# Optimization experiments

Measured on AMD Instinct MI355X. Metric: run time of the kernel, lower is better.

The kernel has to match this reference:

```python
"""Two consecutive layers of a bidirectional hybrid encoder trunk (Griffin-style parallel branches with learned gates).

Each layer:
  h = RMSNorm(x)
  one combined input projection h @ w_in -> [q | k | v | r | decay low-rank (fwd, bwd) | pool input | merge gates]
  branch A: bidirectional gated linear attention (GLA, chunked form), 4 heads; forward scan + backward scan with
            separate low-rank decay parameters, summed; per-head RMSNorm, swish output gate, projection to D_MODEL
  branch B: multi-scale centred pooling mixer (PoolFormer style), 4 channel groups with windows 2/4/8/16
            (cumulative-sum form, mean minus token), per-group linear map to D_MODEL/4 each, per-channel scale
  merge:    sigmoid(g_A) * y_A + sigmoid(g_B) * y_B, then one output projection, residual add
  h2 = RMSNorm(x); SwiGLU FFN; residual add
Final RMSNorm.

Inputs: x (BATCH, SEQ, D_MODEL) float32 plus per-layer parameters stacked on a leading DEPTH axis.
Output: (BATCH, SEQ, D_MODEL).
"""
import jax, jax.numpy as jnp
from jax import lax
import numpy as np

D_MODEL = 1024
BATCH = 2
SEQ = 16384
DEPTH = 2

GLA_HEADS = 4
GLA_KEY_DIM = D_MODEL // 2
GLA_VALUE_DIM = D_MODEL
GLA_HEAD_K = GLA_KEY_DIM // GLA_HEADS
GATE_RANK = 16
GATE_NORMALIZER = 16.0
CHUNK = 64
POOL_GROUPS = 4
POOL_WIDTH = D_MODEL // 2
POOL_GROUP_W = POOL_WIDTH // POOL_GROUPS
POOL_OUT_GROUP_W = D_MODEL // POOL_GROUPS
POOL_WINDOWS = (2, 4, 8, 16)
N_BRANCHES = 2
D_FF = -(-8 * D_MODEL // (3 * 256)) * 256
IN_WIDTH = 2 * GLA_KEY_DIM + 2 * GLA_VALUE_DIM + 2 * GATE_RANK + POOL_WIDTH + N_BRANCHES * D_MODEL
EPS = 1e-6


def rmsnorm(x, g):
    xf = x.astype(jnp.float32)
    y = xf * lax.rsqrt(jnp.mean(xf * xf, axis=-1, keepdims=True) + EPS)
    return (y * g.astype(jnp.float32)).astype(x.dtype)


def gla_chunked(q, k, v, log_a, include_diag):
    """Gated linear attention, one direction, chunked form.
    S_t = diag(alpha_t) S_{t-1} + k_t^T v_t ; o_t = q_t S_t (include_diag) or q_t diag(alpha_t) S_{t-1} (strict).
    q, k, log_a: (B, H, L, DK); v: (B, H, L, DV). Returns (B, H, L, DV) float32."""
    bsz, heads, length, dk = q.shape
    dv = v.shape[-1]
    n = length // CHUNK
    q = q.reshape(bsz, heads, n, CHUNK, dk).astype(jnp.float32)
    k = k.reshape(bsz, heads, n, CHUNK, dk).astype(jnp.float32)
    v = v.reshape(bsz, heads, n, CHUNK, dv).astype(jnp.float32)
    b = jnp.cumsum(log_a.reshape(bsz, heads, n, CHUNK, dk).astype(jnp.float32), axis=3)
    b_last = b[:, :, :, -1:, :]
    q_e = q * jnp.exp(b)
    k_e = k * jnp.exp(-b)
    k_d = k * jnp.exp(b_last - b)
    mask = jnp.tril(jnp.ones((CHUNK, CHUNK), dtype=bool), 0 if include_diag else -1)
    scores = jnp.einsum('bhncd,bhnsd->bhncs', q_e, k_e)
    scores = jnp.where(mask, scores, 0.0)
    o_intra = jnp.einsum('bhncs,bhnse->bhnce', scores, v)
    kv = jnp.einsum('bhnsd,bhnse->bhnde', k_d, v)
    decay = jnp.exp(b_last[:, :, :, 0, :])

    def step(state, inp):
        kv_n, dec_n = inp
        return dec_n[..., None] * state + kv_n, state

    s0 = jnp.zeros((bsz, heads, dk, dv), jnp.float32)
    _, s_in = lax.scan(step, s0, (jnp.moveaxis(kv, 2, 0), jnp.moveaxis(decay, 2, 0)))
    s_in = jnp.moveaxis(s_in, 0, 2)
    o_inter = jnp.einsum('bhncd,bhnde->bhnce', q_e, s_in)
    return (o_intra + o_inter).reshape(bsz, heads, length, dv)


def to_heads(t, heads):
    bsz, length, width = t.shape
    return t.reshape(bsz, length, heads, width // heads).transpose(0, 2, 1, 3)


def multiscale_pool(u):
    """Centred mean over windows 2/4/8/16 per channel group (valid positions only) minus the token.
    u: (B, L, POOL_WIDTH) -> (B, L, POOL_GROUPS, POOL_GROUP_W) float32."""
    bsz, length, _ = u.shape
    ug = u.reshape(bsz, length, POOL_GROUPS, POOL_GROUP_W).astype(jnp.float32)
    cs = jnp.concatenate([jnp.zeros((bsz, 1, POOL_GROUPS, POOL_GROUP_W), jnp.float32),
                          jnp.cumsum(ug, axis=1)], axis=1)
    pos = jnp.arange(length)[:, None]
    win = jnp.array(POOL_WINDOWS, dtype=jnp.int32)[None, :]
    lo = jnp.clip(pos - win // 2, 0, length)
    hi = jnp.clip(pos + win - win // 2, 0, length)
    gi = jnp.arange(POOL_GROUPS)[None, :]
    window_sum = cs[:, hi, gi] - cs[:, lo, gi]
    count = (hi - lo).astype(jnp.float32)[None, :, :, None]
    return window_sum / count - ug


def setup_inputs(seed: int = 0) -> dict:
    key = jax.random.key(seed)
    ks = jax.random.split(key, 16)

    def nrm(k, shape, scale):
        return jax.random.normal(k, shape, jnp.float32) * scale

    return {
        'x': nrm(ks[0], (BATCH, SEQ, D_MODEL), 1.0),
        'norm_mix': 1.0 + nrm(ks[1], (DEPTH, D_MODEL), 0.05),
        'w_in': nrm(ks[2], (DEPTH, D_MODEL, IN_WIDTH), D_MODEL ** -0.5),
        'w_decay_up_fwd': nrm(ks[3], (DEPTH, GATE_RANK, GLA_KEY_DIM), GATE_RANK ** -0.5),
        'b_decay_fwd': nrm(ks[4], (DEPTH, GLA_KEY_DIM), 0.1),
        'w_decay_up_bwd': nrm(ks[5], (DEPTH, GATE_RANK, GLA_KEY_DIM), GATE_RANK ** -0.5),
        'b_decay_bwd': nrm(ks[6], (DEPTH, GLA_KEY_DIM), 0.1),
        'gla_norm': 1.0 + nrm(ks[7], (DEPTH, GLA_VALUE_DIM), 0.05),
        'w_branch_gla': nrm(ks[8], (DEPTH, GLA_VALUE_DIM, D_MODEL), GLA_VALUE_DIM ** -0.5),
        'w_pool_group': nrm(ks[9], (DEPTH, POOL_GROUPS, POOL_GROUP_W, POOL_OUT_GROUP_W), POOL_GROUP_W ** -0.5),
        'pool_scale': 1.0 + nrm(ks[10], (DEPTH, D_MODEL), 0.05),
        'w_out': nrm(ks[11], (DEPTH, D_MODEL, D_MODEL), D_MODEL ** -0.5),
        'norm_ffn': 1.0 + nrm(ks[12], (DEPTH, D_MODEL), 0.05),
        'w_ffn_in': nrm(ks[13], (DEPTH, D_MODEL, 2 * D_FF), D_MODEL ** -0.5),
        'w_ffn_out': nrm(ks[14], (DEPTH, D_FF, D_MODEL), D_FF ** -0.5),
        'norm_final': 1.0 + nrm(ks[15], (D_MODEL,), 0.05),
    }


def reference(x, norm_mix, w_in, w_decay_up_fwd, b_decay_fwd, w_decay_up_bwd, b_decay_bwd,
              gla_norm, w_branch_gla, w_pool_group, pool_scale, w_out, norm_ffn,
              w_ffn_in, w_ffn_out, norm_final):
    bsz, length, _ = x.shape
    split_sizes = [GLA_KEY_DIM, GLA_KEY_DIM, GLA_VALUE_DIM, GLA_VALUE_DIM, GATE_RANK, GATE_RANK,
                   POOL_WIDTH, D_MODEL, D_MODEL]
    split_points = [int(p) for p in np.cumsum(split_sizes)[:-1]]
    for l in range(DEPTH):
        h = rmsnorm(x, norm_mix[l])
        proj = h @ w_in[l]
        q, k, v, r, lr_f, lr_b, u, g_a, g_b = jnp.split(proj, split_points, axis=-1)

        log_a_f = jax.nn.log_sigmoid((lr_f @ w_decay_up_fwd[l] + b_decay_fwd[l]).astype(jnp.float32)) / GATE_NORMALIZER
        log_a_b = jax.nn.log_sigmoid((lr_b @ w_decay_up_bwd[l] + b_decay_bwd[l]).astype(jnp.float32)) / GATE_NORMALIZER
        qh = to_heads(q, GLA_HEADS) * (GLA_HEAD_K ** -0.5)
        kh = to_heads(k, GLA_HEADS)
        vh = to_heads(v, GLA_HEADS)
        af = to_heads(log_a_f, GLA_HEADS)
        ab = to_heads(log_a_b, GLA_HEADS)
        o_fwd = gla_chunked(qh, kh, vh, af, include_diag=True)
        o_bwd = jnp.flip(gla_chunked(jnp.flip(qh, 2), jnp.flip(kh, 2), jnp.flip(vh, 2), jnp.flip(ab, 2),
                                     include_diag=False), 2)
        o = o_fwd + o_bwd
        o = o * lax.rsqrt(jnp.mean(o * o, axis=-1, keepdims=True) + EPS)
        o = o.transpose(0, 2, 1, 3).reshape(bsz, length, GLA_VALUE_DIM) * gla_norm[l].astype(jnp.float32)
        o = (o * jax.nn.silu(r.astype(jnp.float32))).astype(x.dtype)
        y_a = o @ w_branch_gla[l]

        pooled = multiscale_pool(u)
        y_b = jnp.einsum('blgc,gcd->blgd', pooled, w_pool_group[l]).reshape(bsz, length, D_MODEL)
        y_b = (y_b * pool_scale[l]).astype(x.dtype)

        merged = jax.nn.sigmoid(g_a) * y_a + jax.nn.sigmoid(g_b) * y_b
        x = x + merged @ w_out[l]

        h2 = rmsnorm(x, norm_ffn[l])
        gate, up = jnp.split(h2 @ w_ffn_in[l], 2, axis=-1)
        x = x + (jax.nn.silu(gate) * up) @ w_ffn_out[l]
    return rmsnorm(x, norm_final)
```

## Files before the change

kernel.hip:

```cpp
#include <hip/hip_runtime.h>
#include <hip/hip_cooperative_groups.h>
namespace cg = cooperative_groups;

#ifndef MK_SINGLE_LAUNCH
#define MK_SINGLE_LAUNCH 1
#endif

#define LAS __attribute__((address_space(3)))
typedef unsigned short bf16_t;
typedef short bf16x8 __attribute__((ext_vector_type(8)));
typedef float f32x4 __attribute__((ext_vector_type(4)));
typedef unsigned u32x4 __attribute__((ext_vector_type(4)));
typedef unsigned u32x2 __attribute__((ext_vector_type(2)));

constexpr int T_TOK = 32768, SEQL = 16384, DM = 1024, PW = 3584, NA = 3840, NB = 2048, DFF = 2816, INW = 5664;
constexpr int LDS_BYTES = 155136;

constexpr size_t SZ_WA = (size_t)NA * 1024 * 2, SZ_WB = (size_t)NB * 1024 * 2, SZ_WGA = (size_t)1024 * 1024 * 2, SZ_WPOOL = (size_t)1024 * 512 * 2,
                 SZ_WOUT = (size_t)1024 * 1024 * 2, SZ_WF1 = (size_t)2 * DFF * 1024 * 2, SZ_WF2 = (size_t)1024 * DFF * 2;
constexpr size_t WO_A = 0, WO_B = WO_A + SZ_WA, WO_GA = WO_B + SZ_WB, WO_POOL = WO_GA + SZ_WGA, WO_OUT = WO_POOL + SZ_WPOOL, WO_F1 = WO_OUT + SZ_WOUT,
                 WO_F2 = WO_F1 + SZ_WF1, SZ_WLAYER = WO_F2 + SZ_WF2;
constexpr size_t OFF_W = 0;
constexpr size_t OFF_XB = OFF_W + 2 * SZ_WLAYER;
constexpr size_t OFF_PROJ = OFF_XB + (size_t)T_TOK * 1024 * 2;
constexpr size_t OFF_LR = OFF_PROJ + (size_t)T_TOK * PW * 2;
constexpr size_t OFF_E = OFF_LR + (size_t)T_TOK * 32 * 4;
constexpr size_t OFF_DLOG = OFF_E + (size_t)16 * 32 * 32768 * 4;
constexpr size_t OFF_O = OFF_DLOG + (size_t)16 * 32 * 128 * 4;
constexpr size_t OFF_SSQ = OFF_O + (size_t)T_TOK * 1024 * 2;
constexpr size_t OFF_BAR = OFF_SSQ + (size_t)T_TOK * 16 * 4;
constexpr size_t OFF_RS = OFF_BAR + 128 * 256;
constexpr size_t WS_NEEDED = OFF_RS + (size_t)T_TOK * 4;

struct Params {
    const float* x_in; const float* norm_mix; const float* w_in; const float* wdu_f; const float* bd_f; const float* wdu_b; const float* bd_b;
    const float* gla_norm; const float* w_ga; const float* w_pool; const float* pool_scale; const float* w_out; const float* norm_ffn;
    const float* w_f1; const float* w_f2; const float* norm_final;
    float* xf; char* ws;
    int phase_lo, phase_hi;
};

typedef float f32x2 __attribute__((ext_vector_type(2)));
typedef __bf16 bf16x2_t __attribute__((ext_vector_type(2)));
__device__ __forceinline__ unsigned cvt_pk_bf16(float lo, float hi) { const f32x2 v = {lo, hi}; const bf16x2_t b = __builtin_convertvector(v, bf16x2_t); return __builtin_bit_cast(unsigned, b); }
__device__ __forceinline__ float bf2f(unsigned short b) { return __uint_as_float(((unsigned)b) << 16); }
__device__ __forceinline__ float bflo(unsigned w) { return __uint_as_float(w << 16); }
__device__ __forceinline__ float bfhi(unsigned w) { return __uint_as_float(w & 0xffff0000u); }
__device__ __forceinline__ unsigned short f2bf(float f) { return (unsigned short)(cvt_pk_bf16(f, 0.f) & 0xffffu); }
__device__ __forceinline__ float sigmoidf_(float x) { return __builtin_amdgcn_rcpf(1.f + __expf(-x)); }

namespace pg8 {
constexpr int BM = 256, BK = 64, HALF = 128, HTB = HALF * BK * 2, STAGE_BYTES = 8 * HTB, NXCD = 8, WGM = 8;
__device__ __forceinline__ int lds_byte(int r, int c) { const int st = (r >> 4) * 2 + (c >> 5), rr = r & 15, cc = c & 31, ob = rr * 64 + cc * 2; return st * 1024 + (ob ^ (((ob >> 9) & 1) << 5)); }
__device__ __forceinline__ void stage_rc(int b, int& R, int& C) { const int st = b / 1024, sb = b % 1024, swz = sb ^ (((sb >> 9) & 1) << 5); R = (st >> 1) * 16 + swz / 64; C = (st & 1) * 32 + (swz % 64) / 2; }
__device__ __forceinline__ int perm32(int rho) { const int n = rho >> 4, i = rho & 15; return 8 * (i >> 2) + 4 * n + (i & 3); }
struct Unit { int pm, pn; };
struct Gemm { const bf16_t* A; const bf16_t* Bt; int M, N, K, lda; };
struct StaticOrder {
    int nM, nN, nwg, G, c;
    __device__ void init(int M, int N, int G_, int c_) { nM = M / BM; nN = N / BM; nwg = nM * nN; G = G_; c = c_; }
    __device__ bool next(int i, Unit& u) const {
        const long L = (long)i * G + c; if (L >= nwg) return false;
        int wgid = (int)L; { const int q = nwg / NXCD, r = nwg % NXCD, xcd = wgid % NXCD, off = wgid / NXCD; wgid = (xcd < r ? xcd * (q + 1) : r * (q + 1) + (xcd - r) * q) + off; }
        const int nig = WGM * nN, gid = wgid / nig, fm = gid * WGM, gsz = (nM - fm) < WGM ? (nM - fm) : WGM;
        u.pm = fm + ((wgid % nig) % gsz); u.pn = (wgid % nig) / gsz; return true;
    }
};

template <class Epi, int APN = 0, bool ALIGN_EPI = true, bool SP2 = true>
__device__ __forceinline__ void gemm_phase(LAS unsigned char* lds, const Gemm g, const StaticOrder& S, const Epi& E) {
    int tid = threadIdx.x; asm volatile("" : "+v"(tid));
    const int wid = __builtin_amdgcn_readfirstlane(tid >> 6), lane = tid & 63, wr = wid >> 2, wc = wid & 3, fr = lane & 15, fq = lane >> 4;
    int K = g.K; asm volatile("" : "+s"(K));
    const int nt = K / BK;
    unsigned voffA[2], voffB[2];
#pragma unroll
    for (int i = 0; i < 2; ++i) { int R, C; stage_rc(tid * 16 + i * 8192, R, C); const int Rb = Epi::PERM ? ((R & ~31) + perm32(R & 31)) : R;
        voffA[i] = (unsigned)(R * g.lda + C) * 2u; voffB[i] = (unsigned)(Rb * K + C) * 2u; }
    const size_t kstep = (size_t)(BK * 2);
    const size_t hstepA = (size_t)HALF * g.lda * 2, hstepB = (size_t)HALF * K * 2;
    const size_t tstepA = 2 * hstepA, tstepB = 2 * hstepB;
    const unsigned ldsw = (unsigned)wid * 1024u;
    const int aoff = lds_byte(wr * 64 + fr, fq * 8), boff = lds_byte(wc * 32 + fr, fq * 8);
#define PG8_SA(b, h) (((b) * 2 + (h)) * HTB)
#define PG8_SB(b, h) ((4 + (b) * 2 + (h)) * HTB)
#define PG8_STAGE(bufoff, gbase, voff) do { _Pragma("unroll") for (int _i = 0; _i < 2; ++_i) \
        __builtin_amdgcn_global_load_lds((const unsigned*)((const char*)(gbase) + (voff)[_i]), (LAS unsigned*)(lds + (bufoff) + ldsw + _i * 8192), 16, 0, 0); } while (0)
#define PG8_LDA(dst, b, h) do { _Pragma("unroll") for (int m = 0; m < 4; ++m) _Pragma("unroll") for (int k = 0; k < 2; ++k) dst[m][k] = *(const LAS bf16x8*)(lds + PG8_SA(b, h) + aoff + m * 2048 + k * 1024); } while (0)
#define PG8_LDB(dst, b, h) do { _Pragma("unroll") for (int n = 0; n < 2; ++n) _Pragma("unroll") for (int k = 0; k < 2; ++k) dst[n][k] = *(const LAS bf16x8*)(lds + PG8_SB(b, h) + boff + n * 2048 + k * 1024); } while (0)
#define PG8_MMA(ai, bj, At, Bt) do { __builtin_amdgcn_s_setprio(1); _Pragma("unroll") for (int m = 0; m < 4; ++m) _Pragma("unroll") for (int n = 0; n < 2; ++n) _Pragma("unroll") for (int k = 0; k < 2; ++k) \
        acc[ai][bj][m][n] = __builtin_amdgcn_mfma_f32_16x16x32_bf16(Bt[n][k], At[m][k], acc[ai][bj][m][n], 0, 0, 0); __builtin_amdgcn_s_setprio(0); } while (0)
#define PG8_WAIT_V(n) asm volatile("s_waitcnt vmcnt(" #n ")" ::: "memory")
#define PG8_WAIT_L(n) asm volatile("s_waitcnt lgkmcnt(" #n ")" ::: "memory")
#define PG8_BAR __builtin_amdgcn_s_barrier()
#define PG8_SCHED __builtin_amdgcn_sched_barrier(0)
    Unit cur, nxt; int ui = 0;
    if (!S.next(0, cur)) return;
    f32x4 acc[2][2][4][2];
#pragma unroll
    for (int a = 0; a < 2; ++a)
#pragma unroll
        for (int b = 0; b < 2; ++b)
#pragma unroll
            for (int m = 0; m < 4; ++m)
#pragma unroll
                for (int n = 0; n < 2; ++n) acc[a][b][m][n] = (f32x4){0.f, 0.f, 0.f, 0.f};
    bf16x8 At[4][2], B0[2][2], B1[2][2];
    const char* cA = (const char*)g.A + (size_t)cur.pm * tstepA + (size_t)cur.pn * APN; const char* cB = (const char*)g.Bt + (size_t)cur.pn * tstepB;
    if constexpr (SP2) {
        PG8_STAGE(PG8_SB(0, 0), cB, voffB); PG8_STAGE(PG8_SB(0, 1), cB + hstepB, voffB); PG8_STAGE(PG8_SA(0, 0), cA, voffA); PG8_STAGE(PG8_SA(0, 1), cA + hstepA, voffA);
        if (wr == 1) PG8_BAR;
        PG8_WAIT_V(2); PG8_BAR;
        PG8_STAGE(PG8_SB(1, 0), cB + kstep, voffB); PG8_STAGE(PG8_SA(1, 0), cA + kstep, voffA); PG8_STAGE(PG8_SB(1, 1), cB + hstepB + kstep, voffB);
        PG8_WAIT_V(6); PG8_BAR;
    } else {
        PG8_STAGE(PG8_SB(0, 0), cB, voffB); PG8_STAGE(PG8_SA(0, 0), cA, voffA); PG8_STAGE(PG8_SB(0, 1), cB + hstepB, voffB); PG8_STAGE(PG8_SA(0, 1), cA + hstepA, voffA);
        if (wr == 1) PG8_BAR;
        PG8_WAIT_V(4); PG8_BAR;
        PG8_STAGE(PG8_SB(1, 0), cB + kstep, voffB); PG8_STAGE(PG8_SA(1, 0), cA + kstep, voffA); PG8_STAGE(PG8_SB(1, 1), cB + hstepB + kstep, voffB);
        PG8_WAIT_V(6); PG8_BAR;
    }
    for (;;) {
        const bool has_next = S.next(ui + 1, nxt);
        const unsigned rsoff = (unsigned)STAGE_BYTES + (unsigned)(ui & 1) * 1024u;
        if constexpr (Epi::NEEDS_RS) { if (wid < 4) __builtin_amdgcn_global_load_lds((const unsigned*)(E.rsv + cur.pm * 256 + wid * 64 + lane), (LAS unsigned*)(lds + rsoff + wid * 256), 4, 0, 0); }
        const char* nA = has_next ? (const char*)g.A + (size_t)nxt.pm * tstepA + (size_t)nxt.pn * APN : cA; const char* nB = has_next ? (const char*)g.Bt + (size_t)nxt.pn * tstepB : cB;
        for (int t = 0; t < nt; t += 2) {
            const bool last = (t == nt - 2);
            const char* a1 = cA + (size_t)(t + 1) * kstep;
            const char* a2 = last ? nA : cA + (size_t)(t + 2) * kstep; const char* b2 = last ? nB : cB + (size_t)(t + 2) * kstep;
            const char* a3 = a2 + kstep; const char* b3 = b2 + kstep;
            if constexpr (SP2) {
            PG8_LDB(B0, 0, 0); PG8_LDB(B1, 0, 1); PG8_SCHED; PG8_LDA(At, 0, 0); PG8_STAGE(PG8_SA(1, 1), a1 + hstepA, voffA);
            PG8_WAIT_V(8); PG8_WAIT_L(0); PG8_BAR; PG8_MMA(0, 0, At, B0); PG8_MMA(0, 1, At, B1); PG8_BAR; PG8_SCHED;
            PG8_LDA(At, 0, 1); PG8_STAGE(PG8_SB(0, 0), b2, voffB); PG8_STAGE(PG8_SB(0, 1), b2 + hstepB, voffB); PG8_STAGE(PG8_SA(0, 0), a2, voffA);
            PG8_WAIT_V(8); PG8_WAIT_L(0); PG8_BAR; PG8_MMA(1, 0, At, B0); PG8_MMA(1, 1, At, B1); PG8_BAR; PG8_SCHED;
            PG8_LDB(B0, 1, 0); PG8_LDB(B1, 1, 1); PG8_SCHED; PG8_LDA(At, 1, 0); PG8_STAGE(PG8_SA(0, 1), a2 + hstepA, voffA);
            PG8_WAIT_V(8); PG8_WAIT_L(0); PG8_BAR; PG8_MMA(0, 0, At, B0); PG8_MMA(0, 1, At, B1); PG8_BAR; PG8_SCHED;
            PG8_LDA(At, 1, 1); PG8_STAGE(PG8_SB(1, 0), b3, voffB); PG8_STAGE(PG8_SB(1, 1), b3 + hstepB, voffB); PG8_STAGE(PG8_SA(1, 0), a3, voffA);
            PG8_WAIT_V(8); PG8_WAIT_L(0); PG8_BAR; PG8_MMA(1, 0, At, B0); PG8_MMA(1, 1, At, B1); PG8_BAR; PG8_SCHED;
            } else {
            PG8_LDB(B0, 0, 0); PG8_SCHED; PG8_LDA(At, 0, 0); PG8_STAGE(PG8_SA(1, 1), a1 + hstepA, voffA);
            PG8_WAIT_L(8); PG8_BAR; PG8_WAIT_L(0); PG8_MMA(0, 0, At, B0); PG8_BAR; PG8_SCHED;
            PG8_LDB(B1, 0, 1); PG8_STAGE(PG8_SB(0, 0), b2, voffB);
            PG8_BAR; PG8_WAIT_L(0); PG8_MMA(0, 1, At, B1); PG8_BAR;
            PG8_LDA(At, 0, 1); PG8_STAGE(PG8_SA(0, 0), a2, voffA);
            PG8_BAR; PG8_WAIT_L(0); PG8_MMA(1, 0, At, B0); PG8_BAR; PG8_SCHED;
            PG8_STAGE(PG8_SB(0, 1), b2 + hstepB, voffB);
            PG8_WAIT_V(6); PG8_BAR; PG8_MMA(1, 1, At, B1); PG8_BAR;
            PG8_LDB(B0, 1, 0); PG8_SCHED; PG8_LDA(At, 1, 0); PG8_STAGE(PG8_SA(0, 1), a2 + hstepA, voffA);
            PG8_WAIT_L(8); PG8_BAR; PG8_WAIT_L(0); PG8_MMA(0, 0, At, B0); PG8_BAR; PG8_SCHED;
            PG8_LDB(B1, 1, 1); PG8_STAGE(PG8_SB(1, 0), b3, voffB);
            PG8_BAR; PG8_WAIT_L(0); PG8_MMA(0, 1, At, B1); PG8_BAR;
            PG8_LDA(At, 1, 1); PG8_STAGE(PG8_SA(1, 0), a3, voffA);
            PG8_BAR; PG8_WAIT_L(0); PG8_MMA(1, 0, At, B0); PG8_BAR; PG8_SCHED;
            PG8_STAGE(PG8_SB(1, 1), b3 + hstepB, voffB);
            PG8_WAIT_V(6); PG8_BAR; PG8_MMA(1, 1, At, B1); PG8_BAR;
            }
        }
        if constexpr (ALIGN_EPI) { if (wr == 0) PG8_BAR; }
        E(acc, cur, wr, wc, fr, fq, (const LAS float*)(lds + rsoff));
        if (!has_next) break;
#pragma unroll
        for (int a = 0; a < 2; ++a)
#pragma unroll
            for (int b = 0; b < 2; ++b)
#pragma unroll
                for (int m = 0; m < 4; ++m)
#pragma unroll
                    for (int n = 0; n < 2; ++n) acc[a][b][m][n] = (f32x4){0.f, 0.f, 0.f, 0.f};
        cur = nxt; cA = nA; cB = nB; ++ui;
        if constexpr (ALIGN_EPI) { if (wr == 1) PG8_BAR; }
    }
    PG8_WAIT_V(0);
    if constexpr (!ALIGN_EPI) { if (wr == 0) PG8_BAR; }
    PG8_BAR;
#undef PG8_SA
#undef PG8_SB
#undef PG8_STAGE
#undef PG8_LDA
#undef PG8_LDB
#undef PG8_MMA
#undef PG8_WAIT_V
#undef PG8_WAIT_L
#undef PG8_BAR
#undef PG8_SCHED
}
}
using pg8::Unit;

__device__ __forceinline__ float rowscale(const float* ssq, int row) {
    const f32x4* s = (const f32x4*)(ssq + (size_t)row * 16);
    const f32x4 a = s[0], b = s[1], c = s[2], d = s[3];
    const float t = ((a[0] + a[1]) + (a[2] + a[3])) + ((b[0] + b[1]) + (b[2] + b[3])) + ((c[0] + c[1]) + (c[2] + c[3])) + ((d[0] + d[1]) + (d[2] + d[3]));
    return rsqrtf(t * (1.f / 1024.f) + 1e-6f);
}
__device__ __forceinline__ u32x4 pack8(const f32x4 v0, const f32x4 v1) {
    u32x4 w; w.x = cvt_pk_bf16(v0[0], v0[1]); w.y = cvt_pk_bf16(v0[2], v0[3]); w.z = cvt_pk_bf16(v1[0], v1[1]); w.w = cvt_pk_bf16(v1[2], v1[3]); return w;
}

struct EpiA {
    static constexpr bool PERM = true;
    static constexpr bool NEEDS_RS = true; const float* rsv;
    bf16_t* P; bf16_t* lr; const float* ssq;
    __device__ __forceinline__ void operator()(const f32x4 (&acc)[2][2][4][2], const Unit& u, int wr, int wc, int fr, int fq, const LAS float* rsl) const {
        const int row0 = u.pm * 256 + wr * 64 + fr;
#pragma unroll
        for (int ai = 0; ai < 2; ++ai)
#pragma unroll
            for (int m = 0; m < 4; ++m) {
                const int row = row0 + ai * 128 + m * 16; const float rs = rsl[ai * 128 + wr * 64 + m * 16 + fr];
                if (u.pn < 14) {
#pragma unroll
                    for (int bj = 0; bj < 2; ++bj) {
                        const f32x4 v0 = acc[ai][bj][m][0] * rs, v1 = acc[ai][bj][m][1] * rs;
                        *(u32x4*)(P + (size_t)row * PW + u.pn * 256 + bj * 128 + wc * 32 + 8 * fq) = pack8(v0, v1);
                    }
                } else if (wc == 0) {
                    const f32x4 v0 = acc[ai][0][m][0] * rs, v1 = acc[ai][0][m][1] * rs;
                    const u32x4 hi = pack8(v0, v1);
                    const f32x4 d0 = (f32x4){v0[0] - bflo(hi.x), v0[1] - bfhi(hi.x), v0[2] - bflo(hi.y), v0[3] - bfhi(hi.y)};
                    const f32x4 d1 = (f32x4){v1[0] - bflo(hi.z), v1[1] - bfhi(hi.z), v1[2] - bflo(hi.w), v1[3] - bfhi(hi.w)};
                    bf16_t* lp = lr + (size_t)row * 64 + (fq >> 1) * 32 + (fq & 1) * 8;
                    *(u32x4*)lp = hi; *(u32x4*)(lp + 16) = pack8(d0, d1);
                }
            }
    }
};
struct EpiGate {
    static constexpr bool PERM = true;
    static constexpr bool NEEDS_RS = true; const float* rsv;
    bf16_t* P; const float* ssq;
    __device__ __forceinline__ void operator()(const f32x4 (&acc)[2][2][4][2], const Unit& u, int wr, int wc, int fr, int fq, const LAS float* rsl) const {
        const int row0 = u.pm * 256 + wr * 64 + fr;
#pragma unroll
        for (int ai = 0; ai < 2; ++ai)
#pragma unroll
            for (int m = 0; m < 4; ++m) {
                const int row = row0 + ai * 128 + m * 16; const float rs = rsl[ai * 128 + wr * 64 + m * 16 + fr];
#pragma unroll
                for (int bj = 0; bj < 2; ++bj) {
                    f32x4 v0 = acc[ai][bj][m][0] * rs, v1 = acc[ai][bj][m][1] * rs;
#pragma unroll
                    for (int j = 0; j < 4; ++j) { v0[j] = sigmoidf_(v0[j]); v1[j] = sigmoidf_(v1[j]); }
                    *(u32x4*)(P + (size_t)row * PW + u.pn * 256 + bj * 128 + wc * 32 + 8 * fq) = pack8(v0, v1);
                }
            }
    }
};
struct EpiPool {
    static constexpr bool PERM = true;
    static constexpr bool NEEDS_RS = false;
    bf16_t* P; const float* pscale;
    __device__ __forceinline__ void operator()(const f32x4 (&acc)[2][2][4][2], const Unit& u, int wr, int wc, int fr, int fq, const LAS float* rsl) const {
        const int row0 = u.pm * 256 + wr * 64 + fr;
#pragma unroll
        for (int bj = 0; bj < 2; ++bj) {
            const int col = u.pn * 256 + bj * 128 + wc * 32 + 8 * fq;
            const f32x4 p0 = *(const f32x4*)(pscale + col), p1 = *(const f32x4*)(pscale + col + 4);
#pragma unroll
            for (int ai = 0; ai < 2; ++ai)
#pragma unroll
                for (int m = 0; m < 4; ++m) {
                    const int row = row0 + ai * 128 + m * 16;
                    bf16_t* ptr = P + (size_t)row * PW + 1024 + col;
                    const u32x4 g = *(const u32x4*)ptr;
                    f32x4 v0 = acc[ai][bj][m][0] * p0, v1 = acc[ai][bj][m][1] * p1;
                    v0[0] *= bflo(g.x); v0[1] *= bfhi(g.x); v0[2] *= bflo(g.y); v0[3] *= bfhi(g.y);
                    v1[0] *= bflo(g.z); v1[1] *= bfhi(g.z); v1[2] *= bflo(g.w); v1[3] *= bfhi(g.w);
                    *(u32x4*)ptr = pack8(v0, v1);
                    if (m & 1) asm volatile("" ::: "memory");
                }
        }
    }
};
struct EpiMerge {
    static constexpr bool PERM = true;
    static constexpr bool NEEDS_RS = false;
    bf16_t* P;
    __device__ __forceinline__ void operator()(const f32x4 (&acc)[2][2][4][2], const Unit& u, int wr, int wc, int fr, int fq, const LAS float* rsl) const {
        const int row0 = u.pm * 256 + wr * 64 + fr;
#pragma unroll
        for (int ai = 0; ai < 2; ++ai)
#pragma unroll
            for (int m = 0; m < 4; ++m) {
                const int row = row0 + ai * 128 + m * 16;
#pragma unroll
                for (int bj = 0; bj < 2; ++bj) {
                    bf16_t* ptr = P + (size_t)row * PW + u.pn * 256 + bj * 128 + wc * 32 + 8 * fq;
                    const u32x4 g = *(const u32x4*)ptr; const u32x4 t = *(const u32x4*)(ptr + 1024);
                    f32x4 v0 = acc[ai][bj][m][0], v1 = acc[ai][bj][m][1];
                    v0[0] = v0[0] * bflo(g.x) + bflo(t.x); v0[1] = v0[1] * bfhi(g.x) + bfhi(t.x); v0[2] = v0[2] * bflo(g.y) + bflo(t.y); v0[3] = v0[3] * bfhi(g.y) + bfhi(t.y);
                    v1[0] = v1[0] * bflo(g.z) + bflo(t.z); v1[1] = v1[1] * bfhi(g.z) + bfhi(t.z); v1[2] = v1[2] * bflo(g.w) + bflo(t.w); v1[3] = v1[3] * bfhi(g.w) + bfhi(t.w);
                    *(u32x4*)ptr = pack8(v0, v1);
                }
                asm volatile("" ::: "memory");
            }
    }
};
struct EpiRes {
    static constexpr bool PERM = true;
    static constexpr bool NEEDS_RS = false;
    bf16_t* xb; float* ssq;
    __device__ __forceinline__ void operator()(const f32x4 (&acc)[2][2][4][2], const Unit& u, int wr, int wc, int fr, int fq, const LAS float* rsl) const {
        const int row0 = u.pm * 256 + wr * 64 + fr;
#pragma unroll
        for (int ai = 0; ai < 2; ++ai)
#pragma unroll
            for (int m = 0; m < 4; ++m) {
                const int row = row0 + ai * 128 + m * 16; float s = 0.f;
#pragma unroll
                for (int bj = 0; bj < 2; ++bj) {
                    bf16_t* ptr = xb + (size_t)row * 1024 + u.pn * 256 + bj * 128 + wc * 32 + 8 * fq;
                    const u32x4 g = *(const u32x4*)ptr;
                    f32x4 v0 = acc[ai][bj][m][0], v1 = acc[ai][bj][m][1];
                    v0[0] += bflo(g.x); v0[1] += bfhi(g.x); v0[2] += bflo(g.y); v0[3] += bfhi(g.y);
                    v1[0] += bflo(g.z); v1[1] += bfhi(g.z); v1[2] += bflo(g.w); v1[3] += bfhi(g.w);
                    *(u32x4*)ptr = pack8(v0, v1);
                    s += (v0[0] * v0[0] + v0[1] * v0[1]) + (v0[2] * v0[2] + v0[3] * v0[3]) + (v1[0] * v1[0] + v1[1] * v1[1]) + (v1[2] * v1[2] + v1[3] * v1[3]);
                }
                s += __shfl_xor(s, 16); s += __shfl_xor(s, 32);
                if (fq == 0) ssq[(size_t)row * 16 + u.pn * 4 + wc] = s;
            }
    }
};
struct EpiFfn1 {
    static constexpr bool PERM = true;
    static constexpr bool NEEDS_RS = true; const float* rsv;
    bf16_t* ACT; const float* ssq;
    __device__ __forceinline__ void operator()(const f32x4 (&acc)[2][2][4][2], const Unit& u, int wr, int wc, int fr, int fq, const LAS float* rsl) const {
        const int row0 = u.pm * 256 + wr * 64 + fr;
#pragma unroll
        for (int ai = 0; ai < 2; ++ai)
#pragma unroll
            for (int m = 0; m < 4; ++m) {
                const int row = row0 + ai * 128 + m * 16; const float rs = rsl[ai * 128 + wr * 64 + m * 16 + fr];
                f32x4 o[2];
#pragma unroll
                for (int n = 0; n < 2; ++n)
#pragma unroll
                    for (int j = 0; j < 4; ++j) { const float gt = acc[ai][0][m][n][j] * rs, up = acc[ai][1][m][n][j] * rs; o[n][j] = gt * sigmoidf_(gt) * up; }
                *(u32x4*)(ACT + (size_t)row * DFF + u.pn * 128 + wc * 32 + 8 * fq) = pack8(o[0], o[1]);
            }
    }
};

struct WJob { const float* src; const float* g; bf16_t* dst; int ld, ldd, vlo, vhi, kw; };
__device__ __forceinline__ WJob wjob_decode(const Params& p, int layer, int j) {
    WJob w; w.g = nullptr; w.vlo = 0; w.vhi = 256; w.kw = 256;
    bf16_t* W = (bf16_t*)(p.ws + OFF_W + (size_t)layer * SZ_WLAYER);
    if (j < 480) { const int nb = j >> 2, kb = j & 3, n0 = nb * 32; int c0;
        if (n0 < 3072) c0 = n0; else if (n0 < 3584) c0 = 3104 + (n0 - 3072); else if (n0 == 3584) c0 = 3072; else { c0 = 0; w.vhi = 0; }
        w.src = p.w_in + (size_t)layer * 1024 * INW + (size_t)kb * 256 * INW + c0; w.ld = INW; w.g = p.norm_mix + layer * 1024 + kb * 256;
        w.dst = (bf16_t*)((char*)W + WO_A) + (size_t)n0 * 1024 + kb * 256; w.ldd = 1024; return w; }
    j -= 480;
    if (j < 256) { const int nb = j >> 2, kb = j & 3, n0 = nb * 32;
        w.src = p.w_in + (size_t)layer * 1024 * INW + (size_t)kb * 256 * INW + 3616 + n0; w.ld = INW; w.g = p.norm_mix + layer * 1024 + kb * 256;
        w.dst = (bf16_t*)((char*)W + WO_B) + (size_t)n0 * 1024 + kb * 256; w.ldd = 1024; return w; }
    j -= 256;
    if (j < 128) { const int nb = j >> 2, kb = j & 3, n0 = nb * 32;
        w.src = p.w_ga + (size_t)layer * 1024 * 1024 + (size_t)kb * 256 * 1024 + n0; w.ld = 1024;
        w.dst = (bf16_t*)((char*)W + WO_GA) + (size_t)n0 * 1024 + kb * 256; w.ldd = 1024; return w; }
    j -= 128;
    if (j < 64) { const int nb = j >> 1, kb = j & 1, n0 = nb * 32, grp = n0 >> 8;
        w.src = p.w_pool + (size_t)layer * 4 * 128 * 256 + (size_t)grp * 128 * 256 + (n0 & 255); w.ld = 256;
        w.vlo = 0; w.vhi = kb == 0 ? 128 : 0; w.kw = kb == 0 ? 128 : 0;
        w.dst = (bf16_t*)((char*)W + WO_POOL) + (size_t)n0 * 128; w.ldd = 128; return w; }
    j -= 64;
    if (j < 128) { const int nb = j >> 2, kb = j & 3, n0 = nb * 32;
        w.src = p.w_out + (size_t)layer * 1024 * 1024 + (size_t)kb * 256 * 1024 + n0; w.ld = 1024;
        w.dst = (bf16_t*)((char*)W + WO_OUT) + (size_t)n0 * 1024 + kb * 256; w.ldd = 1024; return w; }
    j -= 128;
    if (j < 704) { const int nb = j >> 2, kb = j & 3, n0 = nb * 32, pn = n0 >> 8, within = n0 & 255;
        const int c0 = within < 128 ? 128 * pn + within : DFF + 128 * pn + (within - 128);
        w.src = p.w_f1 + (size_t)layer * 1024 * 2 * DFF + (size_t)kb * 256 * 2 * DFF + c0; w.ld = 2 * DFF; w.g = p.norm_ffn + layer * 1024 + kb * 256;
        w.dst = (bf16_t*)((char*)W + WO_F1) + (size_t)n0 * 1024 + kb * 256; w.ldd = 1024; return w; }
    j -= 704;
    { const int nb = j / 11, kb = j % 11, n0 = nb * 32;
        w.src = p.w_f2 + (size_t)layer * DFF * 1024 + (size_t)kb * 256 * 1024 + n0; w.ld = 1024;
        w.dst = (bf16_t*)((char*)W + WO_F2) + (size_t)n0 * DFF + kb * 256; w.ldd = DFF; return w; }
}

__device__ __forceinline__ void phase_prep(LAS unsigned char* lds, const Params& p) {
    int tid = threadIdx.x; asm volatile("" : "+v"(tid));
    const int wid = tid >> 6, lane = tid & 63;
    {
        f32x4 v[4]; WJob w, wn; int buf = 0;
#define PREP_LOAD(W_) do { _Pragma("unroll") for (int ps = 0; ps < 4; ++ps) { const int kk = (tid >> 3) + 64 * ps, c4 = (tid & 7) * 4; \
            v[ps] = (f32x4){0.f, 0.f, 0.f, 0.f}; \
            if (kk >= (W_).vlo && kk < (W_).vhi) { v[ps] = *(const f32x4*)((W_).src + (size_t)kk * (W_).ld + c4); if ((W_).g) v[ps] = v[ps] * (W_).g[kk]; } } } while (0)
        int job = blockIdx.x;
        if (job < 2 * 2112) { w = wjob_decode(p, job / 2112, job % 2112); PREP_LOAD(w); }
        for (; job < 2 * 2112; job += gridDim.x) {
            const int tb = buf * 33792;
#pragma unroll
            for (int ps = 0; ps < 4; ++ps) { const int kk = (tid >> 3) + 64 * ps, c4 = (tid & 7) * 4;
#pragma unroll
                for (int e = 0; e < 4; ++e) *(LAS float*)(lds + tb + (kk * 33 + c4 + e) * 4) = v[ps][e]; }
            __syncthreads();
            const int nj = job + gridDim.x;
            if (nj < 2 * 2112) { wn = wjob_decode(p, nj / 2112, nj % 2112); PREP_LOAD(wn); }
            { const int n = tid & 31, s = tid >> 5; unsigned pk[8];
#pragma unroll
                for (int e = 0; e < 8; ++e) { const float a = *(LAS float*)(lds + tb + ((s * 16 + 2 * e) * 33 + n) * 4), b = *(LAS float*)(lds + tb + ((s * 16 + 2 * e + 1) * 33 + n) * 4); pk[e] = cvt_pk_bf16(a, b); }
                bf16_t* d = w.dst + (size_t)n * w.ldd + s * 16;
                if (s * 16 < w.kw) { *(u32x4*)d = (u32x4){pk[0], pk[1], pk[2], pk[3]}; *(u32x4*)(d + 8) = (u32x4){pk[4], pk[5], pk[6], pk[7]}; } }
            w = wn; buf ^= 1;
        }
#undef PREP_LOAD
        __syncthreads();
    }
    bf16_t* xb = (bf16_t*)(p.ws + OFF_XB); float* ssq = (float*)(p.ws + OFF_SSQ);
    for (int row0 = blockIdx.x * 8 + wid; row0 < T_TOK; row0 += gridDim.x * 16) {
        f32x4 v[2][4]; bool ok[2];
#pragma unroll
        for (int u = 0; u < 2; ++u) { const int row = row0 + u * gridDim.x * 8; ok[u] = row < T_TOK;
            if (ok[u]) { const float* src = p.x_in + (size_t)row * 1024 + lane * 16;
#pragma unroll
                for (int i = 0; i < 4; ++i) v[u][i] = *(const f32x4*)(src + 4 * i); } }
#pragma unroll
        for (int u = 0; u < 2; ++u) if (ok[u]) { const int row = row0 + u * gridDim.x * 8;
            float s = 0.f;
#pragma unroll
            for (int i = 0; i < 4; ++i) s += (v[u][i][0] * v[u][i][0] + v[u][i][1] * v[u][i][1]) + (v[u][i][2] * v[u][i][2] + v[u][i][3] * v[u][i][3]);
#pragma unroll
            for (int o = 32; o >= 1; o >>= 1) s += __shfl_xor(s, o);
            bf16_t* dst = xb + (size_t)row * 1024 + lane * 16;
            *(u32x4*)dst = pack8(v[u][0], v[u][1]); *(u32x4*)(dst + 8) = pack8(v[u][2], v[u][3]);
            if (lane < 16) ssq[(size_t)row * 16 + lane] = lane == 0 ? s : 0.f;
            if (lane == 0) ((float*)(p.ws + OFF_RS))[row] = rsqrtf(s * (1.f / 1024.f) + 1e-6f); }
    }
}

#define MFMA16(a, b, c) __builtin_amdgcn_mfma_f32_16x16x32_bf16((a), (b), (c), 0, 0, 0)
template <bool PASS2>
__device__ __forceinline__ void gla_pass(LAS unsigned char* lds, const Params& p, int layer) {
    constexpr int SQ = 0, SKD = 17408, SV = 35840, SP = 69632, SLR = 78848, SDEC = 84992, SST = 85504, SK = SST, SX = SST + 17408, SCOL = SST + 51200;
    int tid = threadIdx.x; asm volatile("" : "+v"(tid));
    const int wid = __builtin_amdgcn_readfirstlane(tid >> 6), lane = tid & 63, fr = lane & 15, fq = lane >> 4;
    const int dk0 = (tid & 63) * 2;
    bf16_t* P = (bf16_t*)(p.ws + OFF_PROJ);
    const bf16_t* LR = (const bf16_t*)(p.ws + OFF_LR);
    bf16_t* E = (bf16_t*)(p.ws + OFF_E);
    bf16_t* QT = (bf16_t*)(p.ws + OFF_E + (size_t)32 * 1024 * 1024);
    float* DL = (float*)(p.ws + OFF_DLOG);
    bf16_t* O = (bf16_t*)(p.ws + OFF_O);
    for (int item = blockIdx.x; item < 256; item += gridDim.x) {
        const int b = item >> 7, h = (item >> 5) & 3, grp = item & 31;
#pragma unroll 1
        for (int dir = 0; dir < 2; ++dir) {
            const int scan = (b * 4 + h) * 2 + dir;
            bf16x8 wB1, wB2; float biasx;
            { const float* Wc = (dir ? p.wdu_b : p.wdu_f) + (size_t)layer * 16 * 512 + h * 128 + wid * 16 + fr;
              float wv[8]; unsigned h1[4], h2[4];
#pragma unroll
              for (int j = 0; j < 8; ++j) wv[j] = Wc[((fq & 1) * 8 + j) * 512];
#pragma unroll
              for (int jp = 0; jp < 4; ++jp) { const float a = wv[2 * jp], bq = wv[2 * jp + 1]; const unsigned hi = cvt_pk_bf16(a, bq);
                  const unsigned lo = cvt_pk_bf16(a - bflo(hi), bq - bfhi(hi)); h1[jp] = hi; h2[jp] = fq < 2 ? lo : 0u; }
              wB1 = __builtin_bit_cast(bf16x8, (u32x4){h1[0], h1[1], h1[2], h1[3]}); wB2 = __builtin_bit_cast(bf16x8, (u32x4){h2[0], h2[1], h2[2], h2[3]});
              biasx = (dir ? p.bd_b : p.bd_f)[layer * 512 + h * 128 + wid * 16 + fr]; }
            f32x4 accS[8][2];
            bf16_t* Eit = E + (size_t)(scan * 32 + grp) * 32768 + (size_t)(wid * 32 + fr) * 128 + 4 * fq;
#pragma unroll
            for (int m8 = 0; m8 < 8; ++m8)
#pragma unroll
                for (int n = 0; n < 2; ++n) accS[m8][n] = (f32x4){0.f, 0.f, 0.f, 0.f};
            float gtot0 = 0.f, gtot1 = 0.f;
            u32x4 rk[2], rq[2], rv[4]; u32x4 rl = (u32x4){0u, 0u, 0u, 0u};
#define GLA_ISSUE(CC) do { const int chunk_ = dir ? 7 - (CC) : (CC); const int t0_ = b * SEQL + grp * 512 + chunk_ * 64; \
                _Pragma("unroll") for (int it = 0; it < 2; ++it) { const int pi = tid + 512 * it, row = pi >> 4, seg = pi & 15; \
                    const bf16_t* src = P + (size_t)(t0_ + row) * PW + h * 128 + seg * 8; rk[it] = *(const u32x4*)(src + 512); } \
                if (tid < 256) { const int row = tid >> 2, seg = tid & 3; rl = *(const u32x4*)(LR + (size_t)(t0_ + row) * 64 + dir * 32 + seg * 8); } } while (0)
            GLA_ISSUE(0);
#pragma unroll 1
            for (int cc = 0; cc < 8; ++cc) {
                const int chunk = dir ? 7 - cc : cc;
                const int t0 = b * SEQL + grp * 512 + chunk * 64;
#pragma unroll
                for (int it = 0; it < 2; ++it) { const int pi = tid + 512 * it, row = pi >> 4, seg = pi & 15;
                    *(LAS u32x4*)(lds + SK + row * 272 + seg * 16) = rk[it];
                    if (PASS2) rq[it] = *(const u32x4*)(P + (size_t)(t0 + row) * PW + h * 128 + seg * 8); }
#pragma unroll
                for (int it = 0; it < 4; ++it) { const int pi = tid + 512 * it, row = pi >> 5, seg = pi & 31;
                    rv[it] = *(const u32x4*)(P + (size_t)(t0 + row) * PW + 1024 + h * 256 + seg * 8); }
                if (tid < 256) { const int row = tid >> 2, seg = tid & 3; *(LAS u32x4*)(lds + SLR + row * 64 + seg * 16) = rl; }
                __syncthreads();
#pragma unroll 1
                for (int m = 0; m < 4; ++m) {
                    const bf16x8 A = *(LAS bf16x8*)(lds + SLR + (m * 16 + fr) * 64 + fq * 16);
                    f32x4 xx = (f32x4){0.f, 0.f, 0.f, 0.f};
                    xx = MFMA16(A, wB1, xx); xx = MFMA16(A, wB2, xx);
#pragma unroll
                    for (int jj = 0; jj < 4; ++jj) { const float x = xx[jj] + biasx; const float ls = fminf(x, 0.f) - __logf(1.f + __expf(-fabsf(x)));
                        *(LAS float*)(lds + SX + ((m * 16 + 4 * fq + jj) * 132 + wid * 16 + fr) * 4) = ls * 0.0625f; }
                }
                if (PASS2) {
#pragma unroll
                    for (int it = 0; it < 2; ++it) { const int pi = tid + 512 * it, row = pi >> 4, seg = pi & 15; *(LAS u32x4*)(lds + SQ + row * 272 + seg * 16) = rq[it]; } }
                __syncthreads();
                float c0[8], c1[8];
#pragma unroll
                for (int e = 0; e < 8; ++e) { const f32x2 t2 = *(LAS f32x2*)(lds + SX + ((wid * 8 + e) * 132 + dk0) * 4); c0[e] = t2.x; c1[e] = t2.y; }
                if (dir == 0) {
#pragma unroll
                    for (int e = 1; e < 8; ++e) { c0[e] += c0[e - 1]; c1[e] += c1[e - 1]; }
                } else {
#pragma unroll
                    for (int e = 6; e >= 0; --e) { c0[e] += c0[e + 1]; c1[e] += c1[e + 1]; }
                }
                { f32x2 t2; t2.x = dir == 0 ? c0[7] : c0[0]; t2.y = dir == 0 ? c1[7] : c1[0]; *(LAS f32x2*)(lds + SCOL + (wid * 128 + dk0) * 4) = t2; }
                __syncthreads();
                float tot0 = 0.f, tot1 = 0.f, offs0 = 0.f, offs1 = 0.f;
#pragma unroll
                for (int s = 0; s < 8; ++s) { const f32x2 t2 = *(LAS f32x2*)(lds + SCOL + (s * 128 + dk0) * 4); tot0 += t2.x; tot1 += t2.y;
                    const bool inc = dir == 0 ? (s < wid) : (s > wid); offs0 += inc ? t2.x : 0.f; offs1 += inc ? t2.y : 0.f; }
                const float etot0 = __expf(tot0), etot1 = __expf(tot1), eg0 = __expf(gtot0), eg1 = __expf(gtot1);
                unsigned kd0p[4], kd1p[4]; float kd0prev = 0.f, kd1prev = 0.f;
#pragma unroll
                for (int e = 0; e < 8; ++e) { const int i = wid * 8 + e;
                    const float ec0 = __expf(c0[e] + offs0), ec1 = __expf(c1[e] + offs1), inv0 = __builtin_amdgcn_rcpf(ec0), inv1 = __builtin_amdgcn_rcpf(ec1);
                    const unsigned kw = *(LAS unsigned*)(lds + SK + i * 272 + dk0 * 2);
                    const float k0 = bflo(kw), k1 = bfhi(kw);
                    const float kd0 = k0 * (etot0 * inv0), kd1 = k1 * (etot1 * inv1);
                    if (PASS2) { const unsigned qw = *(LAS unsigned*)(lds + SQ + i * 272 + dk0 * 2);
                        const float qe0 = bflo(qw) * 0.08838834764831845f * ec0, qe1 = bfhi(qw) * 0.08838834764831845f * ec1;
                        *(LAS unsigned*)(lds + SQ + i * 272 + dk0 * 2) = cvt_pk_bf16(qe0, qe1);
                        const unsigned qt = cvt_pk_bf16(qe0 * eg0, qe1 * eg1);
                        if (dir == 0) *(unsigned*)(QT + (size_t)(t0 + i) * 512 + h * 128 + dk0) = qt; else *(unsigned*)(P + (size_t)(t0 + i) * PW + h * 128 + dk0) = qt;
                        *(LAS unsigned*)(lds + SK + i * 272 + dk0 * 2) = cvt_pk_bf16(k0 * inv0, k1 * inv1); }
                    if (e & 1) { kd0p[e >> 1] = cvt_pk_bf16(kd0prev, kd0); kd1p[e >> 1] = cvt_pk_bf16(kd1prev, kd1); } else { kd0prev = kd0; kd1prev = kd1; } }
                *(LAS u32x4*)(lds + SKD + dk0 * 144 + wid * 16) = (u32x4){kd0p[0], kd0p[1], kd0p[2], kd0p[3]};
                *(LAS u32x4*)(lds + SKD + (dk0 + 1) * 144 + wid * 16) = (u32x4){kd1p[0], kd1p[1], kd1p[2], kd1p[3]};
                if (wid == 0) { f32x2 t2; t2.x = etot0; t2.y = etot1; *(LAS f32x2*)(lds + SDEC + dk0 * 4) = t2; }
                gtot0 += tot0; gtot1 += tot1;
#pragma unroll
                for (int it = 0; it < 4; ++it) { const int pi = tid + 512 * it, row = pi >> 5, seg = pi & 31;
                    *(LAS u32x4*)(lds + SV + row * 528 + seg * 16) = rv[it]; }
                __syncthreads();
                if (PASS2) {
                    f32x4 accP[2];
#pragma unroll
                    for (int s = 0; s < 2; ++s) { const int tt = wid * 2 + s, ib = tt >> 2, jb = tt & 3; f32x4 a = (f32x4){0.f, 0.f, 0.f, 0.f};
#pragma unroll
                        for (int kb = 0; kb < 4; ++kb) { const bf16x8 A = *(LAS bf16x8*)(lds + SK + (jb * 16 + fr) * 272 + (kb * 32 + fq * 8) * 2);
                            const bf16x8 B = *(LAS bf16x8*)(lds + SQ + (ib * 16 + fr) * 272 + (kb * 32 + fq * 8) * 2); a = MFMA16(A, B, a); }
                        accP[s] = a; }
                    __syncthreads();
#pragma unroll
                    for (int s = 0; s < 2; ++s) { const int tt = wid * 2 + s, ib = tt >> 2, jb = tt & 3; const int i = ib * 16 + fr, jbase = jb * 16 + 4 * fq; float v[4];
#pragma unroll
                        for (int jj = 0; jj < 4; ++jj) { const int j = jbase + jj; const bool keep = dir == 0 ? (j <= i) : (j > i); v[jj] = keep ? accP[s][jj] : 0.f; }
                        *(LAS u32x2*)(lds + SP + i * 144 + jbase * 2) = (u32x2){cvt_pk_bf16(v[0], v[1]), cvt_pk_bf16(v[2], v[3])}; }
#pragma unroll
                    for (int m8 = 0; m8 < 8; ++m8)
#pragma unroll
                        for (int n = 0; n < 2; ++n) { const f32x4 sv = accS[m8][n];
                            *(LAS u32x2*)(lds + SST + (wid * 32 + n * 16 + fr) * 272 + (m8 * 16 + 4 * fq) * 2) = (u32x2){cvt_pk_bf16(sv[0], sv[1]), cvt_pk_bf16(sv[2], sv[3])}; }
                    __syncthreads();
                }
                bf16x8 vf[2][2];
#pragma unroll
                for (int n = 0; n < 2; ++n)
#pragma unroll
                    for (int kb2 = 0; kb2 < 2; ++kb2) { unsigned w[4];
#pragma unroll
                        for (int jp = 0; jp < 4; ++jp) { const unsigned lo = *(LAS unsigned short*)(lds + SV + (kb2 * 32 + fq * 8 + 2 * jp) * 528 + (wid * 32 + n * 16 + fr) * 2);
                            const unsigned hi = *(LAS unsigned short*)(lds + SV + (kb2 * 32 + fq * 8 + 2 * jp + 1) * 528 + (wid * 32 + n * 16 + fr) * 2); w[jp] = lo | (hi << 16); }
                        vf[n][kb2] = __builtin_bit_cast(bf16x8, (u32x4){w[0], w[1], w[2], w[3]}); }
                if (PASS2) {
#pragma unroll
                    for (int n = 0; n < 2; ++n) {
                        f32x4 accO[4];
#pragma unroll
                        for (int m = 0; m < 4; ++m) accO[m] = (f32x4){0.f, 0.f, 0.f, 0.f};
#pragma unroll
                        for (int kb = 0; kb < 4; ++kb) { const bf16x8 A = *(LAS bf16x8*)(lds + SST + (wid * 32 + n * 16 + fr) * 272 + (kb * 32 + fq * 8) * 2);
#pragma unroll
                            for (int m = 0; m < 4; ++m) { const bf16x8 B = *(LAS bf16x8*)(lds + SQ + (m * 16 + fr) * 272 + (kb * 32 + fq * 8) * 2); accO[m] = MFMA16(A, B, accO[m]); } }
#pragma unroll
                        for (int kb2 = 0; kb2 < 2; ++kb2)
#pragma unroll
                            for (int m = 0; m < 4; ++m) { const bf16x8 B = *(LAS bf16x8*)(lds + SP + (m * 16 + fr) * 144 + (kb2 * 32 + fq * 8) * 2); accO[m] = MFMA16(vf[n][kb2], B, accO[m]); }
#pragma unroll
                        for (int m = 0; m < 4; ++m) { bf16_t* dst = O + (size_t)(t0 + m * 16 + fr) * 1024 + h * 256 + wid * 32 + n * 16 + 4 * fq; f32x4 v = accO[m];
                            if (dir) { const u32x2 old = *(const u32x2*)dst; v[0] += bflo(old.x); v[1] += bfhi(old.x); v[2] += bflo(old.y); v[3] += bfhi(old.y); }
                            *(u32x2*)dst = (u32x2){cvt_pk_bf16(v[0], v[1]), cvt_pk_bf16(v[2], v[3])}; }
                        asm volatile("" ::: "memory");
                    }
                }
                if (cc < 7) GLA_ISSUE(cc + 1);
#pragma unroll
                for (int m8 = 0; m8 < 8; ++m8) { const f32x4 d = *(LAS f32x4*)(lds + SDEC + (m8 * 16 + 4 * fq) * 4);
#pragma unroll
                    for (int n = 0; n < 2; ++n) accS[m8][n] = accS[m8][n] * d;
#pragma unroll
                    for (int kb2 = 0; kb2 < 2; ++kb2) { const bf16x8 A = *(LAS bf16x8*)(lds + SKD + (m8 * 16 + fr) * 144 + (kb2 * 32 + fq * 8) * 2);
#pragma unroll
                        for (int n = 0; n < 2; ++n) accS[m8][n] = MFMA16(A, vf[n][kb2], accS[m8][n]); } }
                __syncthreads();
            }
            {
#pragma unroll
                for (int m8 = 0; m8 < 8; ++m8)
#pragma unroll
                    for (int n = 0; n < 2; ++n)
                        *(u32x2*)(Eit + n * 16 * 128 + m8 * 16) = (u32x2){cvt_pk_bf16(accS[m8][n][0], accS[m8][n][1]), cvt_pk_bf16(accS[m8][n][2], accS[m8][n][3])};
                if (wid == 0) { DL[(scan * 32 + grp) * 128 + dk0] = gtot0; DL[(scan * 32 + grp) * 128 + dk0 + 1] = gtot1; }
            }
        }
    }
}

#undef GLA_ISSUE
__device__ __forceinline__ void phase_combine(const Params& p) {
    bf16_t* E = (bf16_t*)(p.ws + OFF_E); const float* DL = (const float*)(p.ws + OFF_DLOG);
    int tid = threadIdx.x; asm volatile("" : "+v"(tid));
    for (int idx = blockIdx.x * 512 + tid; idx < 16 * 4096; idx += gridDim.x * 512) {
        const int scan = idx >> 12, e8 = idx & 4095, dk0 = (e8 & 15) * 8, dir = scan & 1;
        float R[8];
#pragma unroll
        for (int i = 0; i < 8; ++i) R[i] = 0.f;
#pragma unroll 1
        for (int q4 = 0; q4 < 4; ++q4) {
            u32x4 ev[8]; f32x4 d0[8], d1[8];
#pragma unroll
            for (int gg = 0; gg < 8; ++gg) { const int go = q4 * 8 + gg, g = dir ? 31 - go : go;
                ev[gg] = *(const u32x4*)(E + (size_t)(scan * 32 + g) * 32768 + e8 * 8);
                d0[gg] = *(const f32x4*)(DL + (scan * 32 + g) * 128 + dk0); d1[gg] = *(const f32x4*)(DL + (scan * 32 + g) * 128 + dk0 + 4); }
#pragma unroll
            for (int gg = 0; gg < 8; ++gg) { const int go = q4 * 8 + gg, g = dir ? 31 - go : go;
                *(u32x4*)(E + (size_t)(scan * 32 + g) * 32768 + e8 * 8) = (u32x4){cvt_pk_bf16(R[0], R[1]), cvt_pk_bf16(R[2], R[3]), cvt_pk_bf16(R[4], R[5]), cvt_pk_bf16(R[6], R[7])};
                const u32x4 w = ev[gg];
                R[0] = R[0] * __expf(d0[gg][0]) + bflo(w.x); R[1] = R[1] * __expf(d0[gg][1]) + bfhi(w.x); R[2] = R[2] * __expf(d0[gg][2]) + bflo(w.y); R[3] = R[3] * __expf(d0[gg][3]) + bfhi(w.y);
                R[4] = R[4] * __expf(d1[gg][0]) + bflo(w.z); R[5] = R[5] * __expf(d1[gg][1]) + bfhi(w.z); R[6] = R[6] * __expf(d1[gg][2]) + bflo(w.w); R[7] = R[7] * __expf(d1[gg][3]) + bfhi(w.w); }
        }
    }
}

__device__ __forceinline__ void gla_light(LAS unsigned char* lds, const Params& p, int layer) {
    constexpr int SSTF = 0, SSTB = 69632, SSS = 139264;
    int tid = threadIdx.x; asm volatile("" : "+v"(tid));
    const int wid = __builtin_amdgcn_readfirstlane(tid >> 6), lane = tid & 63, fr = lane & 15, fq = lane >> 4, mt = wid & 3, hv = wid >> 2;
    bf16_t* P = (bf16_t*)(p.ws + OFF_PROJ);
    const bf16_t* E = (const bf16_t*)(p.ws + OFF_E);
    const bf16_t* QT = (const bf16_t*)(p.ws + OFF_E + (size_t)32 * 1024 * 1024);
    const bf16_t* O = (const bf16_t*)(p.ws + OFF_O);
    for (int item = blockIdx.x; item < 256; item += gridDim.x) {
        const int b = item >> 7, h = (item >> 5) & 3, grp = item & 31;
        const int scanf = (b * 4 + h) * 2;
        __syncthreads();
#pragma unroll
        for (int it = 0; it < 8; ++it) { const int pi = tid + 512 * it, row = pi >> 4, seg = pi & 15;
            const u32x4 vf_ = *(const u32x4*)(E + (size_t)(scanf * 32 + grp) * 32768 + row * 128 + seg * 8);
            const u32x4 vb_ = *(const u32x4*)(E + (size_t)((scanf + 1) * 32 + grp) * 32768 + row * 128 + seg * 8);
            *(LAS u32x4*)(lds + SSTF + row * 272 + seg * 16) = vf_; *(LAS u32x4*)(lds + SSTB + row * 272 + seg * 16) = vb_; }
        __syncthreads();
        f32x4 gn[8];
#pragma unroll
        for (int n = 0; n < 8; ++n) gn[n] = *(const f32x4*)(p.gla_norm + layer * 1024 + h * 256 + hv * 128 + n * 16 + 4 * fq);
#pragma unroll 1
        for (int cc = 0; cc < 8; ++cc) {
            const size_t tok = (size_t)(b * SEQL + grp * 512 + cc * 64 + mt * 16 + fr);
            bf16x8 bq[2][4];
#pragma unroll
            for (int kb = 0; kb < 4; ++kb) { bq[0][kb] = *(const bf16x8*)(QT + tok * 512 + h * 128 + kb * 32 + fq * 8); bq[1][kb] = *(const bf16x8*)(P + tok * PW + h * 128 + kb * 32 + fq * 8); }
            u32x2 oo[8], rr[8];
#pragma unroll
            for (int n = 0; n < 8; ++n) { oo[n] = *(const u32x2*)(O + tok * 1024 + h * 256 + hv * 128 + n * 16 + 4 * fq);
                rr[n] = *(const u32x2*)(P + tok * PW + 2048 + h * 256 + hv * 128 + n * 16 + 4 * fq); }
            f32x4 accO[8];
#pragma unroll
            for (int n = 0; n < 8; ++n) accO[n] = (f32x4){0.f, 0.f, 0.f, 0.f};
#pragma unroll
            for (int dir = 0; dir < 2; ++dir)
#pragma unroll
                for (int kb = 0; kb < 4; ++kb)
#pragma unroll
                    for (int n = 0; n < 8; ++n) { const bf16x8 A = *(LAS bf16x8*)(lds + (dir ? SSTB : SSTF) + (hv * 128 + n * 16 + fr) * 272 + (kb * 32 + fq * 8) * 2);
                        accO[n] = MFMA16(A, bq[dir][kb], accO[n]); }
            float s = 0.f;
#pragma unroll
            for (int n = 0; n < 8; ++n) { f32x4 v = accO[n]; v[0] += bflo(oo[n].x); v[1] += bfhi(oo[n].x); v[2] += bflo(oo[n].y); v[3] += bfhi(oo[n].y); accO[n] = v;
                s += (v[0] * v[0] + v[1] * v[1]) + (v[2] * v[2] + v[3] * v[3]); }
            s += __shfl_xor(s, 16); s += __shfl_xor(s, 32);
            const int sb = SSS + (cc & 1) * 512;
            if (fq == 0) *(LAS float*)(lds + sb + (hv * 64 + mt * 16 + fr) * 4) = s;
            __syncthreads();
            const float tot = *(LAS float*)(lds + sb + (mt * 16 + fr) * 4) + *(LAS float*)(lds + sb + (64 + mt * 16 + fr) * 4);
            const float rn = rsqrtf(tot * (1.f / 256.f) + 1e-6f);
#pragma unroll
            for (int n = 0; n < 8; ++n) { const float r0 = bflo(rr[n].x), r1 = bfhi(rr[n].x), r2 = bflo(rr[n].y), r3 = bfhi(rr[n].y);
                const f32x4 v = accO[n] * rn * gn[n];
                *(u32x2*)(P + tok * PW + 2048 + h * 256 + hv * 128 + n * 16 + 4 * fq) =
                    (u32x2){cvt_pk_bf16(v[0] * (r0 * sigmoidf_(r0)), v[1] * (r1 * sigmoidf_(r1))), cvt_pk_bf16(v[2] * (r2 * sigmoidf_(r2)), v[3] * (r3 * sigmoidf_(r3)))}; }
        }
    }
}

__device__ __forceinline__ void phase_gating(const Params& p, int layer) {
    int tid = threadIdx.x; asm volatile("" : "+v"(tid));
    const int wid = tid >> 6, lane = tid & 63;
    bf16_t* P = (bf16_t*)(p.ws + OFF_PROJ); const bf16_t* O = (const bf16_t*)(p.ws + OFF_O);
    const float* gn = p.gla_norm + layer * 1024 + lane * 16;
    f32x4 g4[4];
#pragma unroll
    for (int i = 0; i < 4; ++i) g4[i] = *(const f32x4*)(gn + 4 * i);
    for (int t0 = blockIdx.x * 8 + wid; t0 < T_TOK; t0 += gridDim.x * 16) {
        u32x4 oo[2][2], rr[2][2]; bool ok[2];
#pragma unroll
        for (int u = 0; u < 2; ++u) { const int t = t0 + u * gridDim.x * 8; ok[u] = t < T_TOK;
            if (ok[u]) { oo[u][0] = *(const u32x4*)(O + (size_t)t * 1024 + lane * 16); oo[u][1] = *(const u32x4*)(O + (size_t)t * 1024 + lane * 16 + 8);
                const bf16_t* rp = P + (size_t)t * PW + 2048 + lane * 16; rr[u][0] = *(const u32x4*)rp; rr[u][1] = *(const u32x4*)(rp + 8); } }
#pragma unroll
        for (int u = 0; u < 2; ++u) if (ok[u]) { const int t = t0 + u * gridDim.x * 8;
            bf16_t* rp = P + (size_t)t * PW + 2048 + lane * 16;
            const u32x4 o0 = oo[u][0], o1 = oo[u][1], r0 = rr[u][0], r1 = rr[u][1];
            float ov[16], rv[16];
            ov[0] = bflo(o0.x); ov[1] = bfhi(o0.x); ov[2] = bflo(o0.y); ov[3] = bfhi(o0.y); ov[4] = bflo(o0.z); ov[5] = bfhi(o0.z); ov[6] = bflo(o0.w); ov[7] = bfhi(o0.w);
            ov[8] = bflo(o1.x); ov[9] = bfhi(o1.x); ov[10] = bflo(o1.y); ov[11] = bfhi(o1.y); ov[12] = bflo(o1.z); ov[13] = bfhi(o1.z); ov[14] = bflo(o1.w); ov[15] = bfhi(o1.w);
            rv[0] = bflo(r0.x); rv[1] = bfhi(r0.x); rv[2] = bflo(r0.y); rv[3] = bfhi(r0.y); rv[4] = bflo(r0.z); rv[5] = bfhi(r0.z); rv[6] = bflo(r0.w); rv[7] = bfhi(r0.w);
            rv[8] = bflo(r1.x); rv[9] = bfhi(r1.x); rv[10] = bflo(r1.y); rv[11] = bfhi(r1.y); rv[12] = bflo(r1.z); rv[13] = bfhi(r1.z); rv[14] = bflo(r1.w); rv[15] = bfhi(r1.w);
            float s = 0.f;
#pragma unroll
            for (int i = 0; i < 16; ++i) s += ov[i] * ov[i];
            s += __shfl_xor(s, 8); s += __shfl_xor(s, 4); s += __shfl_xor(s, 2); s += __shfl_xor(s, 1);
            const float rn = rsqrtf(s * (1.f / 256.f) + 1e-6f);
            float out[16];
#pragma unroll
            for (int i = 0; i < 16; ++i) { const float r = rv[i]; out[i] = ov[i] * rn * g4[i >> 2][i & 3] * (r * sigmoidf_(r)); }
            *(u32x4*)rp = (u32x4){cvt_pk_bf16(out[0], out[1]), cvt_pk_bf16(out[2], out[3]), cvt_pk_bf16(out[4], out[5]), cvt_pk_bf16(out[6], out[7])};
            *(u32x4*)(rp + 8) = (u32x4){cvt_pk_bf16(out[8], out[9]), cvt_pk_bf16(out[10], out[11]), cvt_pk_bf16(out[12], out[13]), cvt_pk_bf16(out[14], out[15])}; }
    }
}

template <int HW>
__device__ __forceinline__ void pool_run(const bf16_t* P, bf16_t* PO, int t0, int c8) {
    constexpr int NR = 16 + 2 * HW - 1;
    const int pos0 = t0 & (SEQL - 1);
    const bf16_t* base = P + (size_t)t0 * PW + 3072 + c8 * 8;
    u32x4 v[NR];
#pragma unroll
    for (int k = 0; k < NR; ++k) { const int off = k - HW, tt = pos0 + off;
        v[k] = (tt >= 0 && tt < SEQL) ? *(const u32x4*)(base + (long)off * PW) : (u32x4){0u, 0u, 0u, 0u}; }
    float w[8];
#pragma unroll
    for (int i = 0; i < 8; ++i) w[i] = 0.f;
#pragma unroll
    for (int k = 0; k < 2 * HW; ++k) { w[0] += bflo(v[k].x); w[1] += bfhi(v[k].x); w[2] += bflo(v[k].y); w[3] += bfhi(v[k].y); w[4] += bflo(v[k].z); w[5] += bfhi(v[k].z); w[6] += bflo(v[k].w); w[7] += bfhi(v[k].w); }
#pragma unroll
    for (int i = 0; i < 16; ++i) {
        if (i > 0) { const u32x4 a = v[i + 2 * HW - 1], s = v[i - 1];
            w[0] += bflo(a.x) - bflo(s.x); w[1] += bfhi(a.x) - bfhi(s.x); w[2] += bflo(a.y) - bflo(s.y); w[3] += bfhi(a.y) - bfhi(s.y);
            w[4] += bflo(a.z) - bflo(s.z); w[5] += bfhi(a.z) - bfhi(s.z); w[6] += bflo(a.w) - bflo(s.w); w[7] += bfhi(a.w) - bfhi(s.w); }
        const int pos = pos0 + i, lo = pos - HW < 0 ? 0 : pos - HW, hi = pos + HW > SEQL ? SEQL : pos + HW;
        const float ic = 1.f / (float)(hi - lo);
        const u32x4 c = v[HW + i];
        *(u32x4*)(PO + (size_t)(t0 + i) * 512 + c8 * 8) = (u32x4){cvt_pk_bf16(w[0] * ic - bflo(c.x), w[1] * ic - bfhi(c.x)), cvt_pk_bf16(w[2] * ic - bflo(c.y), w[3] * ic - bfhi(c.y)),
                                                                 cvt_pk_bf16(w[4] * ic - bflo(c.z), w[5] * ic - bfhi(c.z)), cvt_pk_bf16(w[6] * ic - bflo(c.w), w[7] * ic - bfhi(c.w))};
    }
}
__device__ __forceinline__ void phase_pool(const Params& p) {
    const bf16_t* P = (const bf16_t*)(p.ws + OFF_PROJ); bf16_t* PO = (bf16_t*)(p.ws + OFF_E);
    int tid = threadIdx.x; asm volatile("" : "+v"(tid));
    const int wid = __builtin_amdgcn_readfirstlane(tid >> 6), lane = tid & 63;
    for (int wi = blockIdx.x * 8 + wid; wi < T_TOK / 16; wi += gridDim.x * 8) {
        const int grp = wi & 3, t0 = (wi >> 2) * 64 + (lane >> 4) * 16, c8 = grp * 16 + (lane & 15);
        if (grp == 0) pool_run<1>(P, PO, t0, c8); else if (grp == 1) pool_run<2>(P, PO, t0, c8); else if (grp == 2) pool_run<4>(P, PO, t0, c8); else pool_run<8>(P, PO, t0, c8);
    }
}

__device__ __forceinline__ void phase_final(const Params& p) {
    int tid = threadIdx.x; asm volatile("" : "+v"(tid));
    const int wid = tid >> 6, lane = tid & 63;
    const float* ssq = (const float*)(p.ws + OFF_SSQ); const bf16_t* xb = (const bf16_t*)(p.ws + OFF_XB);
    f32x4 g4[4];
#pragma unroll
    for (int i = 0; i < 4; ++i) g4[i] = *(const f32x4*)(p.norm_final + lane * 16 + 4 * i);
    for (int row0 = blockIdx.x * 8 + wid; row0 < T_TOK; row0 += gridDim.x * 32) {
        u32x4 v[4][2]; float rs[4]; bool ok[4];
#pragma unroll
        for (int u = 0; u < 4; ++u) { const int row = row0 + u * gridDim.x * 8; ok[u] = row < T_TOK;
            if (ok[u]) { rs[u] = rowscale(ssq, row); const bf16_t* xp = xb + (size_t)row * 1024 + lane * 16; v[u][0] = *(const u32x4*)xp; v[u][1] = *(const u32x4*)(xp + 8); } }
#pragma unroll
        for (int u = 0; u < 4; ++u) if (ok[u]) { const int row = row0 + u * gridDim.x * 8; float* op = p.xf + (size_t)row * 1024 + lane * 16; const float r = rs[u];
            *(f32x4*)(op) = (f32x4){bflo(v[u][0].x), bfhi(v[u][0].x), bflo(v[u][0].y), bfhi(v[u][0].y)} * r * g4[0];
            *(f32x4*)(op + 4) = (f32x4){bflo(v[u][0].z), bfhi(v[u][0].z), bflo(v[u][0].w), bfhi(v[u][0].w)} * r * g4[1];
            *(f32x4*)(op + 8) = (f32x4){bflo(v[u][1].x), bfhi(v[u][1].x), bflo(v[u][1].y), bfhi(v[u][1].y)} * r * g4[2];
            *(f32x4*)(op + 12) = (f32x4){bflo(v[u][1].z), bfhi(v[u][1].z), bflo(v[u][1].w), bfhi(v[u][1].w)} * r * g4[3]; }
    }
}

__device__ __forceinline__ void phase_rs(const Params& p) {
    int tid = threadIdx.x; asm volatile("" : "+v"(tid));
    const float* ssq = (const float*)(p.ws + OFF_SSQ); float* rs = (float*)(p.ws + OFF_RS);
    for (int row = blockIdx.x * 512 + tid; row < T_TOK; row += gridDim.x * 512) rs[row] = rowscale(ssq, row);
}
__device__ __forceinline__ void grid_barrier(unsigned* bar, unsigned k) {
    asm volatile("s_waitcnt vmcnt(0)" ::: "memory");
    __syncthreads();
    if (threadIdx.x == 0) {
        const unsigned nb = gridDim.x, g = blockIdx.x >> 4, ng = (nb + 15u) >> 4, gsz = (nb - 16u * g) < 16u ? (nb - 16u * g) : 16u;
        __builtin_amdgcn_fence(__ATOMIC_RELEASE, "agent");
        asm volatile("s_waitcnt vmcnt(0)" ::: "memory");
        const unsigned old = __hip_atomic_fetch_add(bar + 64 * g, 1u, __ATOMIC_RELAXED, __HIP_MEMORY_SCOPE_AGENT);
        if (old == k * gsz - 1u) {
            const unsigned old2 = __hip_atomic_fetch_add(bar + 64 * 32, 1u, __ATOMIC_RELAXED, __HIP_MEMORY_SCOPE_AGENT);
            if (old2 == k * ng - 1u) for (unsigned j = 0; j < ng; ++j) __hip_atomic_store(bar + 64 * (64 + j), k, __ATOMIC_RELAXED, __HIP_MEMORY_SCOPE_AGENT);
        }
        while (__hip_atomic_load(bar + 64 * (64 + g), __ATOMIC_RELAXED, __HIP_MEMORY_SCOPE_AGENT) < k) __builtin_amdgcn_s_sleep(2);
        __builtin_amdgcn_fence(__ATOMIC_ACQUIRE, "agent");
        asm volatile("s_waitcnt vmcnt(0)" ::: "memory");
    }
    __syncthreads();
}
__global__ void __launch_bounds__(512, 2) mega(const Params p_arg) {
    extern __shared__ __attribute__((aligned(16))) unsigned char shm[];
    LAS unsigned char* lds = (LAS unsigned char*)shm;
    typedef const Params __attribute__((address_space(4))) * KArgPtr;
    const int phase_lo = p_arg.phase_lo, phase_hi = p_arg.phase_hi;
    pg8::StaticOrder S;
    unsigned bar_k = 0;
    for (int ph = phase_lo; ph < phase_hi; ++ph) {
        KArgPtr kp = (KArgPtr)__builtin_amdgcn_kernarg_segment_ptr(); asm volatile("" : "+s"(kp));
        const Params& p = *(const Params*)kp;
        bf16_t* xb = (bf16_t*)(p.ws + OFF_XB); bf16_t* proj = (bf16_t*)(p.ws + OFF_PROJ); float* ssq = (float*)(p.ws + OFF_SSQ);
        if (ph > phase_lo) {
            if (phase_hi > 1000) cg::this_grid().sync();
            grid_barrier((unsigned*)(p.ws + OFF_BAR), ++bar_k);
        }
        if (ph == 0) { phase_prep(lds, p); continue; }
        if (ph == 19) { phase_final(p); continue; }
        const int layer = (ph - 1) / 9, sub = (ph - 1) % 9;
        const char* W = p.ws + OFF_W + (size_t)layer * SZ_WLAYER;
        switch (sub) {
        case 0: { if (layer > 0) { phase_rs(p); grid_barrier((unsigned*)(p.ws + OFF_BAR), ++bar_k); }
                  pg8::Gemm g{xb, (const bf16_t*)(W + WO_A), T_TOK, NA, 1024, 1024}; S.init(g.M, g.N, gridDim.x, blockIdx.x);
                  EpiA e{(const float*)(p.ws + OFF_RS), proj, (bf16_t*)(p.ws + OFF_LR), ssq}; pg8::gemm_phase(lds, g, S, e); } break;
        case 1: gla_pass<true>(lds, p, layer); break;
        case 2: phase_combine(p); break;
        case 3: gla_light(lds, p, layer); break;
        case 4: { pg8::Gemm g{xb, (const bf16_t*)(W + WO_B), T_TOK, NB, 1024, 1024}; S.init(g.M, g.N, gridDim.x, blockIdx.x);
                  EpiGate e{(const float*)(p.ws + OFF_RS), proj, ssq}; pg8::gemm_phase(lds, g, S, e);
                  phase_pool(p); } break;
        case 5: { { pg8::Gemm g{(const bf16_t*)(p.ws + OFF_E), (const bf16_t*)(W + WO_POOL), T_TOK, 1024, 128, 512}; S.init(g.M, g.N, gridDim.x, blockIdx.x);
                    EpiPool e{proj, p.pool_scale + layer * 1024}; pg8::gemm_phase<EpiPool, 256>(lds, g, S, e); }
                  { pg8::Gemm g{proj + 2048, (const bf16_t*)(W + WO_GA), T_TOK, 1024, 1024, PW}; S.init(g.M, g.N, gridDim.x, blockIdx.x);
                    EpiMerge e{proj}; pg8::gemm_phase(lds, g, S, e); } } break;
        case 6: { pg8::Gemm g{proj, (const bf16_t*)(W + WO_OUT), T_TOK, 1024, 1024, PW}; S.init(g.M, g.N, gridDim.x, blockIdx.x);
                  EpiRes e{xb, ssq}; pg8::gemm_phase(lds, g, S, e); } break;
        case 7: { phase_rs(p); grid_barrier((unsigned*)(p.ws + OFF_BAR), ++bar_k);
                  pg8::Gemm g{xb, (const bf16_t*)(W + WO_F1), T_TOK, 2 * DFF, 1024, 1024}; S.init(g.M, g.N, gridDim.x, blockIdx.x);
                  EpiFfn1 e{(const float*)(p.ws + OFF_RS), proj, ssq}; pg8::gemm_phase(lds, g, S, e); } break;
        case 8: { pg8::Gemm g{proj, (const bf16_t*)(W + WO_F2), T_TOK, 1024, DFF, DFF}; S.init(g.M, g.N, gridDim.x, blockIdx.x);
                  EpiRes e{xb, ssq}; pg8::gemm_phase(lds, g, S, e); } break;
        }
    }
}

extern "C" void kernel_launch(void* const* d_in, const int* in_sizes, int n_in, void* d_out, int out_size, void* d_ws, size_t ws_size, hipStream_t stream) {
    (void)in_sizes; (void)n_in; (void)out_size;
    if (ws_size < WS_NEEDED) return;
    Params p{};
    p.x_in = (const float*)d_in[0]; p.norm_mix = (const float*)d_in[1]; p.w_in = (const float*)d_in[2]; p.wdu_f = (const float*)d_in[3]; p.bd_f = (const float*)d_in[4];
    p.wdu_b = (const float*)d_in[5]; p.bd_b = (const float*)d_in[6]; p.gla_norm = (const float*)d_in[7]; p.w_ga = (const float*)d_in[8]; p.w_pool = (const float*)d_in[9];
    p.pool_scale = (const float*)d_in[10]; p.w_out = (const float*)d_in[11]; p.norm_ffn = (const float*)d_in[12]; p.w_f1 = (const float*)d_in[13]; p.w_f2 = (const float*)d_in[14];
    p.norm_final = (const float*)d_in[15];
    p.xf = (float*)d_out; p.ws = (char*)d_ws;
    hipFuncSetAttribute((const void*)mega, hipFuncAttributeMaxDynamicSharedMemorySize, LDS_BYTES);
    int dev = 0, cus = 0, per = 0;
    hipGetDevice(&dev); hipDeviceGetAttribute(&cus, hipDeviceAttributeMultiprocessorCount, dev);
    hipOccupancyMaxActiveBlocksPerMultiprocessor(&per, mega, 512, LDS_BYTES);
    int grid = cus * (per > 0 ? per : 1); if (grid > 256) grid = 256; if (grid < 1) grid = 1;
#if MK_SINGLE_LAUNCH
    p.phase_lo = 0; p.phase_hi = 20;
    hipMemsetAsync((char*)d_ws + OFF_BAR, 0, 128 * 256, stream);
    void* args[] = {(void*)&p};
    hipLaunchCooperativeKernel((const void*)mega, dim3(grid), dim3(512), args, LDS_BYTES, stream);
#else
    for (int ph = 0; ph < 20; ++ph) { p.phase_lo = ph; p.phase_hi = ph + 1; hipLaunchKernelGGL(mega, dim3(grid), dim3(512), LDS_BYTES, stream, p); }
#endif
}
```

Before: 3.065 ms.

## Fuse final RMSNorm into last FFN-down GEMM epilogue with cross-tile row-sum exchange

The last layer's FFN-down GEMM epilogue now adds the residual and computes per-row sum-of-squares partials. It exchanges them across the four N-tiles of a row block through a workspace buffer and a per-row-block spin counter, then writes the final normalized fp32 output directly. This drops the separate final-norm phase and its grid barrier, along with the extra pass over the bf16 residual stream. It relies on all four N-tiles of a row block being resident at once (a bounded spin with no fallback) and skips writing the bf16 residual. It also moves blockIdx/gridDim into scalar registers, adds compiler memory fences in epilogues, and splits the widest pooling window's run into two shorter runs to reduce register pressure.

```diff
diff --git a/kernel.hip b/kernel.hip
--- a/kernel.hip
+++ b/kernel.hip
@@ -30,7 +30,8 @@
 constexpr size_t OFF_SSQ = OFF_O + (size_t)T_TOK * 1024 * 2;
 constexpr size_t OFF_BAR = OFF_SSQ + (size_t)T_TOK * 16 * 4;
 constexpr size_t OFF_RS = OFF_BAR + 128 * 256;
-constexpr size_t WS_NEEDED = OFF_RS + (size_t)T_TOK * 4;
+constexpr size_t OFF_XCH = OFF_RS + (size_t)T_TOK * 4;
+constexpr size_t WS_NEEDED = OFF_XCH + (size_t)128 * 4 * 256 * 4;
 
 struct Params {
     const float* x_in; const float* norm_mix; const float* w_in; const float* wdu_f; const float* bd_f; const float* wdu_b; const float* bd_b;
@@ -42,6 +43,8 @@
 
 typedef float f32x2 __attribute__((ext_vector_type(2)));
 typedef __bf16 bf16x2_t __attribute__((ext_vector_type(2)));
+__device__ __forceinline__ int bid_() { int v = __builtin_amdgcn_readfirstlane((int)blockIdx.x); asm volatile("" : "+s"(v)); return v; }
+__device__ __forceinline__ int nblk_() { int v = __builtin_amdgcn_readfirstlane((int)gridDim.x); asm volatile("" : "+s"(v)); return v; }
 __device__ __forceinline__ unsigned cvt_pk_bf16(float lo, float hi) { const f32x2 v = {lo, hi}; const bf16x2_t b = __builtin_convertvector(v, bf16x2_t); return __builtin_bit_cast(unsigned, b); }
 __device__ __forceinline__ float bf2f(unsigned short b) { return __uint_as_float(((unsigned)b) << 16); }
 __device__ __forceinline__ float bflo(unsigned w) { return __uint_as_float(w << 16); }
@@ -245,6 +248,7 @@
                     for (int j = 0; j < 4; ++j) { v0[j] = sigmoidf_(v0[j]); v1[j] = sigmoidf_(v1[j]); }
                     *(u32x4*)(P + (size_t)row * PW + u.pn * 256 + bj * 128 + wc * 32 + 8 * fq) = pack8(v0, v1);
                 }
+                asm volatile("" ::: "memory");
             }
     }
 };
@@ -324,6 +328,63 @@
             }
     }
 };
+struct EpiResFinal {
+    static constexpr bool PERM = true;
+    static constexpr bool NEEDS_RS = false;
+    char* ws; LAS unsigned char* lx;
+    __device__ __forceinline__ void operator()(const f32x4 (&acc)[2][2][4][2], const Unit& u, int wr, int wc, int fr, int fq, const LAS float* rsl) const {
+        const int row0 = u.pm * 256 + wr * 64 + fr, tid = threadIdx.x;
+        const Params __attribute__((address_space(4)))* kp = (const Params __attribute__((address_space(4)))*)__builtin_amdgcn_kernarg_segment_ptr();
+        const bf16_t* xb = (const bf16_t*)(ws + OFF_XB); float* out = kp->xf; const float* gfin = kp->norm_final;
+        float* xch = (float*)(ws + OFF_XCH); unsigned* cnt = (unsigned*)(ws + OFF_BAR) + 6144;
+#pragma unroll
+        for (int ai = 0; ai < 2; ++ai) {
+#pragma unroll
+            for (int m = 0; m < 4; ++m) { float s = 0.f;
+                u32x4 g2[2];
+#pragma unroll
+                for (int bj = 0; bj < 2; ++bj) g2[bj] = *(const u32x4*)(xb + (size_t)(row0 + ai * 128 + m * 16) * 1024 + u.pn * 256 + bj * 128 + wc * 32 + 8 * fq);
+#pragma unroll
+                for (int bj = 0; bj < 2; ++bj) { const u32x4 gg = g2[bj]; f32x4 v0 = acc[ai][bj][m][0], v1 = acc[ai][bj][m][1];
+                    v0[0] += bflo(gg.x); v0[1] += bfhi(gg.x); v0[2] += bflo(gg.y); v0[3] += bfhi(gg.y); v1[0] += bflo(gg.z); v1[1] += bfhi(gg.z); v1[2] += bflo(gg.w); v1[3] += bfhi(gg.w);
+                    s += (v0[0] * v0[0] + v0[1] * v0[1]) + (v0[2] * v0[2] + v0[3] * v0[3]) + (v1[0] * v1[0] + v1[1] * v1[1]) + (v1[2] * v1[2] + v1[3] * v1[3]); }
+                s += __shfl_xor(s, 16); s += __shfl_xor(s, 32);
+                if (fq == 0) *(LAS float*)(lx + ((ai * 128 + wr * 64 + m * 16 + fr) * 4 + wc) * 4) = s;
+                if (m & 1) asm volatile("" ::: "memory"); }
+        }
+        __builtin_amdgcn_s_waitcnt(0xc07f);
+        __builtin_amdgcn_s_barrier();
+        if (tid < 256) { const f32x4 q = *(LAS f32x4*)(lx + tid * 16);
+            __hip_atomic_store(xch + (size_t)(u.pm * 4 + u.pn) * 256 + tid, (q[0] + q[1]) + (q[2] + q[3]), __ATOMIC_RELAXED, __HIP_MEMORY_SCOPE_AGENT); }
+        asm volatile("s_waitcnt vmcnt(0)" ::: "memory");
+        __builtin_amdgcn_s_barrier();
+        if (tid == 0) { __hip_atomic_fetch_add(cnt + 16 * u.pm, 1u, __ATOMIC_RELAXED, __HIP_MEMORY_SCOPE_AGENT);
+            unsigned polls = 0; while (__hip_atomic_load(cnt + 16 * u.pm, __ATOMIC_RELAXED, __HIP_MEMORY_SCOPE_AGENT) < 4u && ++polls < (1u << 22)) __builtin_amdgcn_s_sleep(1); }
+        __builtin_amdgcn_s_barrier();
+        if (tid < 256) { float t = 0.f;
+#pragma unroll
+            for (int j = 0; j < 4; ++j) t += __hip_atomic_load(xch + (size_t)(u.pm * 4 + j) * 256 + tid, __ATOMIC_RELAXED, __HIP_MEMORY_SCOPE_AGENT);
+            *(LAS float*)(lx + 4096 + tid * 4) = rsqrtf(t * (1.f / 1024.f) + 1e-6f); }
+        __builtin_amdgcn_s_waitcnt(0xc07f);
+        __builtin_amdgcn_s_barrier();
+        f32x4 wf[2][2];
+#pragma unroll
+        for (int bj = 0; bj < 2; ++bj) { const int col = u.pn * 256 + bj * 128 + wc * 32 + 8 * fq; wf[bj][0] = *(const f32x4*)(gfin + col); wf[bj][1] = *(const f32x4*)(gfin + col + 4); }
+#pragma unroll
+        for (int ai = 0; ai < 2; ++ai)
+#pragma unroll
+            for (int m = 0; m < 4; ++m) { const float rs = *(LAS float*)(lx + 4096 + (ai * 128 + wr * 64 + m * 16 + fr) * 4);
+                u32x4 g2[2];
+#pragma unroll
+                for (int bj = 0; bj < 2; ++bj) g2[bj] = *(const u32x4*)(xb + (size_t)(row0 + ai * 128 + m * 16) * 1024 + u.pn * 256 + bj * 128 + wc * 32 + 8 * fq);
+#pragma unroll
+                for (int bj = 0; bj < 2; ++bj) { const u32x4 gg = g2[bj]; f32x4 v0 = acc[ai][bj][m][0], v1 = acc[ai][bj][m][1];
+                    v0[0] += bflo(gg.x); v0[1] += bfhi(gg.x); v0[2] += bflo(gg.y); v0[3] += bfhi(gg.y); v1[0] += bflo(gg.z); v1[1] += bfhi(gg.z); v1[2] += bflo(gg.w); v1[3] += bfhi(gg.w);
+                    float* op = out + (size_t)(row0 + ai * 128 + m * 16) * 1024 + u.pn * 256 + bj * 128 + wc * 32 + 8 * fq;
+                    *(f32x4*)op = v0 * rs * wf[bj][0]; *(f32x4*)(op + 4) = v1 * rs * wf[bj][1]; }
+                if (m & 1) asm volatile("" ::: "memory"); }
+    }
+};
 struct EpiFfn1 {
     static constexpr bool PERM = true;
     static constexpr bool NEEDS_RS = true; const float* rsv;
@@ -341,6 +402,7 @@
 #pragma unroll
                     for (int j = 0; j < 4; ++j) { const float gt = acc[ai][0][m][n][j] * rs, up = acc[ai][1][m][n][j] * rs; o[n][j] = gt * sigmoidf_(gt) * up; }
                 *(u32x4*)(ACT + (size_t)row * DFF + u.pn * 128 + wc * 32 + 8 * fq) = pack8(o[0], o[1]);
+                asm volatile("" ::: "memory");
             }
     }
 };
@@ -389,16 +451,16 @@
 #define PREP_LOAD(W_) do { _Pragma("unroll") for (int ps = 0; ps < 4; ++ps) { const int kk = (tid >> 3) + 64 * ps, c4 = (tid & 7) * 4; \
             v[ps] = (f32x4){0.f, 0.f, 0.f, 0.f}; \
             if (kk >= (W_).vlo && kk < (W_).vhi) { v[ps] = *(const f32x4*)((W_).src + (size_t)kk * (W_).ld + c4); if ((W_).g) v[ps] = v[ps] * (W_).g[kk]; } } } while (0)
-        int job = blockIdx.x;
+        int job = bid_();
         if (job < 2 * 2112) { w = wjob_decode(p, job / 2112, job % 2112); PREP_LOAD(w); }
-        for (; job < 2 * 2112; job += gridDim.x) {
+        for (; job < 2 * 2112; job += nblk_()) {
             const int tb = buf * 33792;
 #pragma unroll
             for (int ps = 0; ps < 4; ++ps) { const int kk = (tid >> 3) + 64 * ps, c4 = (tid & 7) * 4;
 #pragma unroll
                 for (int e = 0; e < 4; ++e) *(LAS float*)(lds + tb + (kk * 33 + c4 + e) * 4) = v[ps][e]; }
             __syncthreads();
-            const int nj = job + gridDim.x;
+            const int nj = job + nblk_();
             if (nj < 2 * 2112) { wn = wjob_decode(p, nj / 2112, nj % 2112); PREP_LOAD(wn); }
             { const int n = tid & 31, s = tid >> 5; unsigned pk[8];
 #pragma unroll
@@ -411,15 +473,15 @@
         __syncthreads();
     }
     bf16_t* xb = (bf16_t*)(p.ws + OFF_XB); float* ssq = (float*)(p.ws + OFF_SSQ);
-    for (int row0 = blockIdx.x * 8 + wid; row0 < T_TOK; row0 += gridDim.x * 16) {
+    for (int row0 = bid_() * 8 + wid; row0 < T_TOK; row0 += nblk_() * 16) {
         f32x4 v[2][4]; bool ok[2];
 #pragma unroll
-        for (int u = 0; u < 2; ++u) { const int row = row0 + u * gridDim.x * 8; ok[u] = row < T_TOK;
+        for (int u = 0; u < 2; ++u) { const int row = row0 + u * nblk_() * 8; ok[u] = row < T_TOK;
             if (ok[u]) { const float* src = p.x_in + (size_t)row * 1024 + lane * 16;
 #pragma unroll
                 for (int i = 0; i < 4; ++i) v[u][i] = *(const f32x4*)(src + 4 * i); } }
 #pragma unroll
-        for (int u = 0; u < 2; ++u) if (ok[u]) { const int row = row0 + u * gridDim.x * 8;
+        for (int u = 0; u < 2; ++u) if (ok[u]) { const int row = row0 + u * nblk_() * 8;
             float s = 0.f;
 #pragma unroll
             for (int i = 0; i < 4; ++i) s += (v[u][i][0] * v[u][i][0] + v[u][i][1] * v[u][i][1]) + (v[u][i][2] * v[u][i][2] + v[u][i][3] * v[u][i][3]);
@@ -441,11 +503,9 @@
     const int dk0 = (tid & 63) * 2;
     bf16_t* P = (bf16_t*)(p.ws + OFF_PROJ);
     const bf16_t* LR = (const bf16_t*)(p.ws + OFF_LR);
-    bf16_t* E = (bf16_t*)(p.ws + OFF_E);
     bf16_t* QT = (bf16_t*)(p.ws + OFF_E + (size_t)32 * 1024 * 1024);
-    float* DL = (float*)(p.ws + OFF_DLOG);
     bf16_t* O = (bf16_t*)(p.ws + OFF_O);
-    for (int item = blockIdx.x; item < 256; item += gridDim.x) {
+    for (int item = bid_(); item < 256; item += nblk_()) {
         const int b = item >> 7, h = (item >> 5) & 3, grp = item & 31;
 #pragma unroll 1
         for (int dir = 0; dir < 2; ++dir) {
@@ -461,7 +521,6 @@
               wB1 = __builtin_bit_cast(bf16x8, (u32x4){h1[0], h1[1], h1[2], h1[3]}); wB2 = __builtin_bit_cast(bf16x8, (u32x4){h2[0], h2[1], h2[2], h2[3]});
               biasx = (dir ? p.bd_b : p.bd_f)[layer * 512 + h * 128 + wid * 16 + fr]; }
             f32x4 accS[8][2];
-            bf16_t* Eit = E + (size_t)(scan * 32 + grp) * 32768 + (size_t)(wid * 32 + fr) * 128 + 4 * fq;
 #pragma unroll
             for (int m8 = 0; m8 < 8; ++m8)
 #pragma unroll
@@ -601,6 +660,9 @@
                 __syncthreads();
             }
             {
+                char* wsl = p.ws; asm volatile("" : "+s"(wsl));
+                bf16_t* Eit = (bf16_t*)(wsl + OFF_E) + (size_t)(scan * 32 + grp) * 32768 + (size_t)(wid * 32 + fr) * 128 + 4 * fq;
+                float* DL = (float*)(wsl + OFF_DLOG);
 #pragma unroll
                 for (int m8 = 0; m8 < 8; ++m8)
 #pragma unroll
@@ -616,7 +678,7 @@
 __device__ __forceinline__ void phase_combine(const Params& p) {
     bf16_t* E = (bf16_t*)(p.ws + OFF_E); const float* DL = (const float*)(p.ws + OFF_DLOG);
     int tid = threadIdx.x; asm volatile("" : "+v"(tid));
-    for (int idx = blockIdx.x * 512 + tid; idx < 16 * 4096; idx += gridDim.x * 512) {
+    for (int idx = bid_() * 512 + tid; idx < 16 * 4096; idx += nblk_() * 512) {
         const int scan = idx >> 12, e8 = idx & 4095, dk0 = (e8 & 15) * 8, dir = scan & 1;
         float R[8];
 #pragma unroll
@@ -646,7 +708,7 @@
     const bf16_t* E = (const bf16_t*)(p.ws + OFF_E);
     const bf16_t* QT = (const bf16_t*)(p.ws + OFF_E + (size_t)32 * 1024 * 1024);
     const bf16_t* O = (const bf16_t*)(p.ws + OFF_O);
-    for (int item = blockIdx.x; item < 256; item += gridDim.x) {
+    for (int item = bid_(); item < 256; item += nblk_()) {
         const int b = item >> 7, h = (item >> 5) & 3, grp = item & 31;
         const int scanf = (b * 4 + h) * 2;
         __syncthreads();
@@ -706,14 +768,14 @@
     f32x4 g4[4];
 #pragma unroll
     for (int i = 0; i < 4; ++i) g4[i] = *(const f32x4*)(gn + 4 * i);
-    for (int t0 = blockIdx.x * 8 + wid; t0 < T_TOK; t0 += gridDim.x * 16) {
+    for (int t0 = bid_() * 8 + wid; t0 < T_TOK; t0 += nblk_() * 16) {
         u32x4 oo[2][2], rr[2][2]; bool ok[2];
 #pragma unroll
-        for (int u = 0; u < 2; ++u) { const int t = t0 + u * gridDim.x * 8; ok[u] = t < T_TOK;
+        for (int u = 0; u < 2; ++u) { const int t = t0 + u * nblk_() * 8; ok[u] = t < T_TOK;
             if (ok[u]) { oo[u][0] = *(const u32x4*)(O + (size_t)t * 1024 + lane * 16); oo[u][1] = *(const u32x4*)(O + (size_t)t * 1024 + lane * 16 + 8);
                 const bf16_t* rp = P + (size_t)t * PW + 2048 + lane * 16; rr[u][0] = *(const u32x4*)rp; rr[u][1] = *(const u32x4*)(rp + 8); } }
 #pragma unroll
-        for (int u = 0; u < 2; ++u) if (ok[u]) { const int t = t0 + u * gridDim.x * 8;
+        for (int u = 0; u < 2; ++u) if (ok[u]) { const int t = t0 + u * nblk_() * 8;
             bf16_t* rp = P + (size_t)t * PW + 2048 + lane * 16;
             const u32x4 o0 = oo[u][0], o1 = oo[u][1], r0 = rr[u][0], r1 = rr[u][1];
             float ov[16], rv[16];
@@ -734,9 +796,9 @@
     }
 }
 
-template <int HW>
+template <int HW, int RL>
 __device__ __forceinline__ void pool_run(const bf16_t* P, bf16_t* PO, int t0, int c8) {
-    constexpr int NR = 16 + 2 * HW - 1;
+    constexpr int NR = RL + 2 * HW - 1;
     const int pos0 = t0 & (SEQL - 1);
     const bf16_t* base = P + (size_t)t0 * PW + 3072 + c8 * 8;
     u32x4 v[NR];
@@ -749,7 +811,7 @@
 #pragma unroll
     for (int k = 0; k < 2 * HW; ++k) { w[0] += bflo(v[k].x); w[1] += bfhi(v[k].x); w[2] += bflo(v[k].y); w[3] += bfhi(v[k].y); w[4] += bflo(v[k].z); w[5] += bfhi(v[k].z); w[6] += bflo(v[k].w); w[7] += bfhi(v[k].w); }
 #pragma unroll
-    for (int i = 0; i < 16; ++i) {
+    for (int i = 0; i < RL; ++i) {
         if (i > 0) { const u32x4 a = v[i + 2 * HW - 1], s = v[i - 1];
             w[0] += bflo(a.x) - bflo(s.x); w[1] += bfhi(a.x) - bfhi(s.x); w[2] += bflo(a.y) - bflo(s.y); w[3] += bfhi(a.y) - bfhi(s.y);
             w[4] += bflo(a.z) - bflo(s.z); w[5] += bfhi(a.z) - bfhi(s.z); w[6] += bflo(a.w) - bflo(s.w); w[7] += bfhi(a.w) - bfhi(s.w); }
@@ -766,7 +828,7 @@
     const int wid = __builtin_amdgcn_readfirstlane(tid >> 6), lane = tid & 63;
     for (int wi = blockIdx.x * 8 + wid; wi < T_TOK / 16; wi += gridDim.x * 8) {
         const int grp = wi & 3, t0 = (wi >> 2) * 64 + (lane >> 4) * 16, c8 = grp * 16 + (lane & 15);
-        if (grp == 0) pool_run<1>(P, PO, t0, c8); else if (grp == 1) pool_run<2>(P, PO, t0, c8); else if (grp == 2) pool_run<4>(P, PO, t0, c8); else pool_run<8>(P, PO, t0, c8);
+        if (grp == 0) pool_run<1, 16>(P, PO, t0, c8); else if (grp == 1) pool_run<2, 16>(P, PO, t0, c8); else if (grp == 2) pool_run<4, 16>(P, PO, t0, c8); else { pool_run<8, 8>(P, PO, t0, c8); pool_run<8, 8>(P, PO, t0 + 8, c8); }
     }
 }
 
@@ -777,13 +839,13 @@
     f32x4 g4[4];
 #pragma unroll
     for (int i = 0; i < 4; ++i) g4[i] = *(const f32x4*)(p.norm_final + lane * 16 + 4 * i);
-    for (int row0 = blockIdx.x * 8 + wid; row0 < T_TOK; row0 += gridDim.x * 32) {
+    for (int row0 = bid_() * 8 + wid; row0 < T_TOK; row0 += nblk_() * 32) {
         u32x4 v[4][2]; float rs[4]; bool ok[4];
 #pragma unroll
-        for (int u = 0; u < 4; ++u) { const int row = row0 + u * gridDim.x * 8; ok[u] = row < T_TOK;
+        for (int u = 0; u < 4; ++u) { const int row = row0 + u * nblk_() * 8; ok[u] = row < T_TOK;
             if (ok[u]) { rs[u] = rowscale(ssq, row); const bf16_t* xp = xb + (size_t)row * 1024 + lane * 16; v[u][0] = *(const u32x4*)xp; v[u][1] = *(const u32x4*)(xp + 8); } }
 #pragma unroll
-        for (int u = 0; u < 4; ++u) if (ok[u]) { const int row = row0 + u * gridDim.x * 8; float* op = p.xf + (size_t)row * 1024 + lane * 16; const float r = rs[u];
+        for (int u = 0; u < 4; ++u) if (ok[u]) { const int row = row0 + u * nblk_() * 8; float* op = p.xf + (size_t)row * 1024 + lane * 16; const float r = rs[u];
             *(f32x4*)(op) = (f32x4){bflo(v[u][0].x), bfhi(v[u][0].x), bflo(v[u][0].y), bfhi(v[u][0].y)} * r * g4[0];
             *(f32x4*)(op + 4) = (f32x4){bflo(v[u][0].z), bfhi(v[u][0].z), bflo(v[u][0].w), bfhi(v[u][0].w)} * r * g4[1];
             *(f32x4*)(op + 8) = (f32x4){bflo(v[u][1].x), bfhi(v[u][1].x), bflo(v[u][1].y), bfhi(v[u][1].y)} * r * g4[2];
@@ -794,13 +856,13 @@
 __device__ __forceinline__ void phase_rs(const Params& p) {
     int tid = threadIdx.x; asm volatile("" : "+v"(tid));
     const float* ssq = (const float*)(p.ws + OFF_SSQ); float* rs = (float*)(p.ws + OFF_RS);
-    for (int row = blockIdx.x * 512 + tid; row < T_TOK; row += gridDim.x * 512) rs[row] = rowscale(ssq, row);
+    for (int row = bid_() * 512 + tid; row < T_TOK; row += nblk_() * 512) rs[row] = rowscale(ssq, row);
 }
 __device__ __forceinline__ void grid_barrier(unsigned* bar, unsigned k) {
     asm volatile("s_waitcnt vmcnt(0)" ::: "memory");
     __syncthreads();
     if (threadIdx.x == 0) {
-        const unsigned nb = gridDim.x, g = blockIdx.x >> 4, ng = (nb + 15u) >> 4, gsz = (nb - 16u * g) < 16u ? (nb - 16u * g) : 16u;
+        const unsigned nb = nblk_(), g = bid_() >> 4, ng = (nb + 15u) >> 4, gsz = (nb - 16u * g) < 16u ? (nb - 16u * g) : 16u;
         __builtin_amdgcn_fence(__ATOMIC_RELEASE, "agent");
         asm volatile("s_waitcnt vmcnt(0)" ::: "memory");
         const unsigned old = __hip_atomic_fetch_add(bar + 64 * g, 1u, __ATOMIC_RELAXED, __HIP_MEMORY_SCOPE_AGENT);
@@ -835,25 +897,26 @@
         const char* W = p.ws + OFF_W + (size_t)layer * SZ_WLAYER;
         switch (sub) {
         case 0: { if (layer > 0) { phase_rs(p); grid_barrier((unsigned*)(p.ws + OFF_BAR), ++bar_k); }
-                  pg8::Gemm g{xb, (const bf16_t*)(W + WO_A), T_TOK, NA, 1024, 1024}; S.init(g.M, g.N, gridDim.x, blockIdx.x);
+                  pg8::Gemm g{xb, (const bf16_t*)(W + WO_A), T_TOK, NA, 1024, 1024}; S.init(g.M, g.N, nblk_(), bid_());
                   EpiA e{(const float*)(p.ws + OFF_RS), proj, (bf16_t*)(p.ws + OFF_LR), ssq}; pg8::gemm_phase(lds, g, S, e); } break;
         case 1: gla_pass<true>(lds, p, layer); break;
         case 2: phase_combine(p); break;
         case 3: gla_light(lds, p, layer); break;
-        case 4: { pg8::Gemm g{xb, (const bf16_t*)(W + WO_B), T_TOK, NB, 1024, 1024}; S.init(g.M, g.N, gridDim.x, blockIdx.x);
+        case 4: { pg8::Gemm g{xb, (const bf16_t*)(W + WO_B), T_TOK, NB, 1024, 1024}; S.init(g.M, g.N, nblk_(), bid_());
                   EpiGate e{(const float*)(p.ws + OFF_RS), proj, ssq}; pg8::gemm_phase(lds, g, S, e);
                   phase_pool(p); } break;
-        case 5: { { pg8::Gemm g{(const bf16_t*)(p.ws + OFF_E), (const bf16_t*)(W + WO_POOL), T_TOK, 1024, 128, 512}; S.init(g.M, g.N, gridDim.x, blockIdx.x);
+        case 5: { { pg8::Gemm g{(const bf16_t*)(p.ws + OFF_E), (const bf16_t*)(W + WO_POOL), T_TOK, 1024, 128, 512}; S.init(g.M, g.N, nblk_(), bid_());
                     EpiPool e{proj, p.pool_scale + layer * 1024}; pg8::gemm_phase<EpiPool, 256>(lds, g, S, e); }
-                  { pg8::Gemm g{proj + 2048, (const bf16_t*)(W + WO_GA), T_TOK, 1024, 1024, PW}; S.init(g.M, g.N, gridDim.x, blockIdx.x);
+                  { pg8::Gemm g{proj + 2048, (const bf16_t*)(W + WO_GA), T_TOK, 1024, 1024, PW}; S.init(g.M, g.N, nblk_(), bid_());
                     EpiMerge e{proj}; pg8::gemm_phase(lds, g, S, e); } } break;
-        case 6: { pg8::Gemm g{proj, (const bf16_t*)(W + WO_OUT), T_TOK, 1024, 1024, PW}; S.init(g.M, g.N, gridDim.x, blockIdx.x);
+        case 6: { pg8::Gemm g{proj, (const bf16_t*)(W + WO_OUT), T_TOK, 1024, 1024, PW}; S.init(g.M, g.N, nblk_(), bid_());
                   EpiRes e{xb, ssq}; pg8::gemm_phase(lds, g, S, e); } break;
         case 7: { phase_rs(p); grid_barrier((unsigned*)(p.ws + OFF_BAR), ++bar_k);
-                  pg8::Gemm g{xb, (const bf16_t*)(W + WO_F1), T_TOK, 2 * DFF, 1024, 1024}; S.init(g.M, g.N, gridDim.x, blockIdx.x);
+                  pg8::Gemm g{xb, (const bf16_t*)(W + WO_F1), T_TOK, 2 * DFF, 1024, 1024}; S.init(g.M, g.N, nblk_(), bid_());
                   EpiFfn1 e{(const float*)(p.ws + OFF_RS), proj, ssq}; pg8::gemm_phase(lds, g, S, e); } break;
-        case 8: { pg8::Gemm g{proj, (const bf16_t*)(W + WO_F2), T_TOK, 1024, DFF, DFF}; S.init(g.M, g.N, gridDim.x, blockIdx.x);
-                  EpiRes e{xb, ssq}; pg8::gemm_phase(lds, g, S, e); } break;
+        case 8: { pg8::Gemm g{proj, (const bf16_t*)(W + WO_F2), T_TOK, 1024, DFF, DFF}; S.init(g.M, g.N, nblk_(), bid_());
+                  if (layer == 1) { EpiResFinal e{p.ws, lds + pg8::STAGE_BYTES + 2048}; pg8::gemm_phase(lds, g, S, e); }
+                  else { EpiRes e{xb, ssq}; pg8::gemm_phase(lds, g, S, e); } } break;
         }
     }
 }
@@ -873,7 +936,7 @@
     hipOccupancyMaxActiveBlocksPerMultiprocessor(&per, mega, 512, LDS_BYTES);
     int grid = cus * (per > 0 ? per : 1); if (grid > 256) grid = 256; if (grid < 1) grid = 1;
 #if MK_SINGLE_LAUNCH
-    p.phase_lo = 0; p.phase_hi = 20;
+    p.phase_lo = 0; p.phase_hi = 19;
     hipMemsetAsync((char*)d_ws + OFF_BAR, 0, 128 * 256, stream);
     void* args[] = {(void*)&p};
     hipLaunchCooperativeKernel((const void*)mega, dim3(grid), dim3(512), args, LDS_BYTES, stream);
```

Measured after the change: 3.012 ms, median of 2. About the same (-1.7%).
